# Kernel tuning notes

Hardware: AMD Instinct MI355X
Metric: run time of the kernel (lower is better)

Reference implementation:

```python
"""One inference step of a hybrid diffusion / flow-matching trunk (DEPTH layers) that serves two groups of requests with the same weights.

Even layers: parallel head groups [grouped-query attention with QK-norm and 2-D axial rotary | bidirectional HGRN2 gated linear recurrence]. They share one combined input projection, and their outputs are concatenated into one output projection.
Odd layers: bidirectional RWKV-7 time mixing.
Every layer is followed by a squared-ReLU MLP. Every sub-layer is pre-RMSNorm with adaLN shift/scale/gate from SiLU(c) for latent tokens or SiLU(c_ctx) for context tokens.
Context tokens read only context tokens. Latent tokens read their own latents plus all cached context tensors.

Inputs:
  x_prompt (BATCH, SEQ, D_MODEL)
  x_sample (DEC_BATCH, DEC_SEQ, D_MODEL)
  cache_attn_k, cache_attn_v (DEC_BATCH, N_EVEN, PAST_LEN, A_KV_HEADS, HEAD_DIM)
  state_hgrn_fwd, state_hgrn_bwd (DEC_BATCH, N_EVEN, B_HEADS, B_DK, B_DV)
  state_rwkv_fwd, state_rwkv_bwd (DEC_BATCH, N_ODD, C_HEADS, C_N, C_N)
  c (DEC_BATCH, D_MODEL), c_ctx (D_MODEL,), then the weights.
Returns the tuple:
  y_prompt (BATCH, SEQ, D_MODEL)
  y_sample (DEC_BATCH, DEC_SEQ, D_MODEL)
  new_attn_k, new_attn_v (BATCH, N_EVEN, SEQ, A_KV_HEADS, HEAD_DIM)
  new_hgrn_fwd, new_hgrn_bwd (BATCH, N_EVEN, B_HEADS, B_DK, B_DV)
  new_rwkv_fwd, new_rwkv_bwd (BATCH, N_ODD, C_HEADS, C_N, C_N)
"""
import jax
import jax.numpy as jnp
from jax import lax

D_MODEL = 1024
BATCH = 16
SEQ = 256
DEPTH = 2
DEC_BATCH = 8
DEC_SEQ = 1024
PAST_LEN = 256

GRID_W = 64
NORM_EPS = 1e-6
D_FF = 4 * D_MODEL
N_EVEN = (DEPTH + 1) // 2
N_ODD = DEPTH // 2

HEAD_DIM = 64
A_HEADS = 8
A_KV_HEADS = 2
A_WIDTH = A_HEADS * HEAD_DIM
A_KV_WIDTH = A_KV_HEADS * HEAD_DIM
Q_BLOCK = 128
ROPE_THETA = 10000.0
ATTN_SCALE = HEAD_DIM ** -0.5

B_HEADS = 8
B_DK = 64
B_DV = 64
B_FDIM = B_HEADS * B_DK
B_VDIM = B_HEADS * B_DV
B_CHUNK = 64

AB_SIZES = (A_WIDTH, A_KV_WIDTH, A_KV_WIDTH, B_FDIM, B_FDIM, B_FDIM, B_VDIM, B_VDIM)
AB_IN = A_WIDTH + 2 * A_KV_WIDTH + 3 * B_FDIM + 2 * B_VDIM
AB_OUT = A_WIDTH + B_VDIM

C_N = 64
C_HEADS = D_MODEL // C_N
DECAY_LORA = 64
AAA_LORA = 64
GATE_LORA = 128
LN_X_EPS = 64e-5


def rms_norm(x, w):
    xf = x.astype(jnp.float32)
    y = xf * lax.rsqrt(jnp.mean(xf * xf, axis=-1, keepdims=True) + NORM_EPS)
    return (y * w.astype(jnp.float32)).astype(x.dtype)


def adaln_vectors(cvec, w, b):
    m = jax.nn.silu(cvec) @ w + b
    return jnp.split(m[:, None, :], 6, axis=-1)


def modulate(h, shift, scale):
    return h * (1 + scale) + shift


def axial_rope_tables(n_tok):
    rows = n_tok // GRID_W
    row = jnp.repeat(jnp.arange(rows), GRID_W).astype(jnp.float32)
    col = jnp.tile(jnp.arange(GRID_W), rows).astype(jnp.float32)
    ax = HEAD_DIM // 2
    inv = ROPE_THETA ** (-jnp.arange(0, ax, 2, dtype=jnp.float32) / ax)
    ang = jnp.concatenate([row[:, None] * inv, col[:, None] * inv], axis=-1)
    return jnp.cos(ang), jnp.sin(ang)


def apply_rope(x, cos, sin):
    xf = x.astype(jnp.float32).reshape(x.shape[:-1] + (HEAD_DIM // 2, 2))
    x0, x1 = xf[..., 0], xf[..., 1]
    c = cos[None, :, None, :]
    s = sin[None, :, None, :]
    out = jnp.stack([x0 * c - x1 * s, x0 * s + x1 * c], axis=-1).reshape(x.shape)
    return out.astype(x.dtype)


def block_attention(q, k, v):
    bsz, n_q, n_h, hd = q.shape
    n_kv = k.shape[2]
    grp = n_h // n_kv
    n_blk = n_q // Q_BLOCK
    qb = jnp.moveaxis(q.reshape(bsz, n_blk, Q_BLOCK, n_kv, grp, hd), 1, 0)

    def one_block(q_blk):
        s = jnp.einsum('bqkgd,btkd->bkgqt', q_blk, k, preferred_element_type=jnp.float32) * ATTN_SCALE
        p = jax.nn.softmax(s, axis=-1).astype(v.dtype)
        return jnp.einsum('bkgqt,btkd->bqkgd', p, v)

    out = lax.map(one_block, qb)
    return jnp.moveaxis(out, 0, 1).reshape(bsz, n_q, n_h * hd)


def gla_chunkwise(q, log_f, k, v, s0):
    bsz, n_tok, n_h, dk = q.shape
    dv = v.shape[-1]
    n_c = n_tok // B_CHUNK
    q, log_f, k = (t.reshape(bsz, n_c, B_CHUNK, n_h, dk) for t in (q, log_f, k))
    v = v.reshape(bsz, n_c, B_CHUNK, n_h, dv)
    b = jnp.cumsum(log_f, axis=2)
    b_end = b[:, :, -1]
    q_dec = q * jnp.exp(b)
    k_inv = k * jnp.exp(-b)
    mask = jnp.tril(jnp.ones((B_CHUNK, B_CHUNK), dtype=bool))
    att = jnp.where(mask, jnp.einsum('bnchk,bnshk->bnhcs', q_dec, k_inv), 0.0)
    o_intra = jnp.einsum('bnhcs,bnshv->bnchv', att, v)
    k_end = k * jnp.exp(b_end[:, :, None] - b)
    ds = jnp.einsum('bnchk,bnchv->bnhkv', k_end, v)
    decay = jnp.exp(b_end)

    def step(s, inp):
        dec, d = inp
        return dec[..., None] * s + d, s

    s_final, s_start = lax.scan(step, s0.astype(jnp.float32), (jnp.moveaxis(decay, 1, 0), jnp.moveaxis(ds, 1, 0)))
    s_start = jnp.moveaxis(s_start, 0, 1)
    o_inter = jnp.einsum('bnchk,bnhkv->bnchv', q_dec, s_start)
    return (o_intra + o_inter).reshape(bsz, n_tok, n_h, dv), s_final


def even_mixer(h, w_in, w_out, q_norm, k_norm, lb, g_norm, ctx):
    bsz, n_tok, _ = h.shape
    offs = []
    acc = 0
    for size in AB_SIZES[:-1]:
        acc += size
        offs.append(acc)
    qa, ka, va, qb, fa, fb, vb, gb = jnp.split(h @ w_in, offs, axis=-1)
    qa = rms_norm(qa.reshape(bsz, n_tok, A_HEADS, HEAD_DIM), q_norm)
    ka = rms_norm(ka.reshape(bsz, n_tok, A_KV_HEADS, HEAD_DIM), k_norm)
    va = va.reshape(bsz, n_tok, A_KV_HEADS, HEAD_DIM)
    if ctx is None:
        keys, vals = ka, va
        s0_f = jnp.zeros((bsz, B_HEADS, B_DK, B_DV), jnp.float32)
        s0_b = s0_f
    else:
        ctx_k, ctx_v, s0_f, s0_b = ctx
        cos, sin = axial_rope_tables(n_tok)
        qa = apply_rope(qa, cos, sin)
        keys = jnp.concatenate([apply_rope(ka, cos, sin), ctx_k.astype(ka.dtype)], axis=1)
        vals = jnp.concatenate([va, ctx_v.astype(va.dtype)], axis=1)
    oa = block_attention(qa, keys, vals)
    lb = lb.reshape(B_HEADS, B_DK)

    def heads_b(t, d):
        return t.astype(jnp.float32).reshape(bsz, n_tok, B_HEADS, d)

    q = jax.nn.silu(heads_b(qb, B_DK))
    v = heads_b(vb, B_DV)
    f_f = lb + (1 - lb) * jax.nn.sigmoid(heads_b(fa, B_DK))
    f_b = lb + (1 - lb) * jax.nn.sigmoid(heads_b(fb, B_DK))
    o_f, s_f = gla_chunkwise(q, jnp.log(f_f), 1 - f_f, v, s0_f)
    o_b, s_b = gla_chunkwise(q[:, ::-1], jnp.log(f_b)[:, ::-1], (1 - f_b)[:, ::-1], v[:, ::-1], s0_b)
    o = rms_norm(o_f + o_b[:, ::-1], g_norm) * jax.nn.silu(heads_b(gb, B_DV))
    ob = o.reshape(bsz, n_tok, B_VDIM).astype(h.dtype)
    y = jnp.concatenate([oa, ob], axis=-1) @ w_out
    return y, (ka, va, s_f, s_b)


def token_shift(x):
    half = x.shape[-1] // 2
    xp = jnp.pad(x, ((0, 0), (1, 1), (0, 0)))
    shifted = jnp.concatenate([xp[:, :-2, :half], xp[:, 2:, half:]], axis=-1)
    return shifted - x


def rwkv7_scan(r, w, k, v, kk, a, s0):
    def step(s, inp):
        r_t, w_t, k_t, v_t, kk_t, a_t = inp
        sa = jnp.einsum('bhvk,bhk->bhv', s, -kk_t)
        s = s * w_t[:, :, None, :] + sa[..., None] * (kk_t * a_t)[:, :, None, :] + v_t[..., None] * k_t[:, :, None, :]
        return s, jnp.einsum('bhvk,bhk->bhv', s, r_t)

    xs = tuple(jnp.moveaxis(t, 1, 0) for t in (r, w, k, v, kk, a))
    s_fin, ys = lax.scan(step, s0.astype(jnp.float32), xs)
    return jnp.moveaxis(ys, 0, 1), s_fin


def odd_mixer(h, mix, wr, wk, wv, wo, w0, w1, w2, a0, a1, a2, g1, g2, k_k, k_a, r_k, ln_w, ln_b, ctx):
    bsz, n_tok, _ = h.shape

    def heads(t):
        return t.astype(jnp.float32).reshape(bsz, n_tok, C_HEADS, C_N)

    xx = token_shift(h)
    xr, xw, xk, xv, xa, xg = [h + xx * mix[i] for i in range(6)]
    r = heads(xr @ wr)
    k = heads(xk @ wk)
    v = heads(xv @ wv)
    g = jax.nn.sigmoid(xg @ g1) @ g2
    kk = k * k_k.astype(jnp.float32).reshape(C_HEADS, C_N)
    kk = kk * lax.rsqrt(jnp.maximum(jnp.sum(kk * kk, axis=-1, keepdims=True), 1e-24))
    k_a_h = k_a.astype(jnp.float32).reshape(C_HEADS, C_N)
    r_k_f = r_k.astype(jnp.float32)
    if ctx is None:
        s0_f = jnp.zeros((bsz, C_HEADS, C_N, C_N), jnp.float32)
        s0_b = s0_f
    else:
        s0_f, s0_b = ctx

    def direction(d, s0):
        w_log = -jax.nn.softplus(-(w0[d] + jnp.tanh(xw @ w1[d]) @ w2[d]).astype(jnp.float32)) - 0.5
        decay = heads(jnp.exp(-jnp.exp(w_log)))
        a = heads(jax.nn.sigmoid((a0[d] + (xa @ a1[d]) @ a2[d]).astype(jnp.float32)))
        kd = k * (1 + (a - 1) * k_a_h)
        seq = (r, decay, kd, v, kk, a)
        if d == 1:
            seq = tuple(t[:, ::-1] for t in seq)
        y, s_fin = rwkv7_scan(*seq, s0)
        if d == 1:
            y = y[:, ::-1]
        bonus = jnp.sum(r * kd * r_k_f, axis=-1, keepdims=True) * v
        return y, bonus, s_fin

    y_f, bonus_f, s_f = direction(0, s0_f)
    y_b, bonus_b, s_b = direction(1, s0_b)
    y = y_f + y_b
    mu = jnp.mean(y, axis=-1, keepdims=True)
    var = jnp.mean(jnp.square(y - mu), axis=-1, keepdims=True)
    yn = ((y - mu) * lax.rsqrt(var + LN_X_EPS)).reshape(bsz, n_tok, D_MODEL) * ln_w + ln_b
    out = (yn + (bonus_f + bonus_b).reshape(bsz, n_tok, D_MODEL)) * g
    return out.astype(h.dtype) @ wo, (s_f, s_b)


def sq_relu_mlp(h, w1, w2):
    return jnp.square(jax.nn.relu(h @ w1)) @ w2


def run_trunk(x, cvec, W, lb_all, cache):
    attn_k, attn_v, hg_f, hg_b, rw_f, rw_b = [], [], [], [], [], []
    for l in range(DEPTH):
        j = l // 2
        sh1, sc1, gt1, sh2, sc2, gt2 = adaln_vectors(cvec, W['ada_w'][l], W['ada_b'][l])
        h = modulate(rms_norm(x, W['norm1_w'][l]), sh1, sc1)
        if l % 2 == 0:
            ctx = None if cache is None else (cache['attn_k'][:, j], cache['attn_v'][:, j], cache['hgrn_fwd'][:, j], cache['hgrn_bwd'][:, j])
            y, (k_c, v_c, s_f, s_b) = even_mixer(h, W['ab_w_in'][j], W['ab_w_out'][j], W['attn_q_norm'][j], W['attn_k_norm'][j], lb_all[j], W['hgrn_g_norm'][j], ctx)
            attn_k.append(k_c)
            attn_v.append(v_c)
            hg_f.append(s_f)
            hg_b.append(s_b)
        else:
            ctx = None if cache is None else (cache['rwkv_fwd'][:, j], cache['rwkv_bwd'][:, j])
            y, (s_f, s_b) = odd_mixer(h, W['rwkv_mix'][j], W['rwkv_wr'][j], W['rwkv_wk'][j], W['rwkv_wv'][j], W['rwkv_wo'][j], W['rwkv_w0'][j], W['rwkv_w1'][j], W['rwkv_w2'][j], W['rwkv_a0'][j], W['rwkv_a1'][j], W['rwkv_a2'][j], W['rwkv_g1'][j], W['rwkv_g2'][j], W['rwkv_k_k'][j], W['rwkv_k_a'][j], W['rwkv_r_k'][j], W['rwkv_ln_w'][j], W['rwkv_ln_b'][j], ctx)
            rw_f.append(s_f)
            rw_b.append(s_b)
        x = x + gt1 * y
        h = modulate(rms_norm(x, W['norm2_w'][l]), sh2, sc2)
        x = x + gt2 * sq_relu_mlp(h, W['mlp_w1'][l], W['mlp_w2'][l])
    if cache is not None:
        return x, None
    return x, (jnp.stack(attn_k, axis=1), jnp.stack(attn_v, axis=1), jnp.stack(hg_f, axis=1), jnp.stack(hg_b, axis=1), jnp.stack(rw_f, axis=1), jnp.stack(rw_b, axis=1))


def setup_inputs(seed: int = 0) -> dict:
    key = jax.random.key(seed)
    keys = jax.random.split(key, 64)
    counter = [0]

    def nxt():
        kk = keys[counter[0]]
        counter[0] += 1
        return kk

    def nrm(shape, scale):
        return scale * jax.random.normal(nxt(), shape, jnp.float32)

    def unif(shape, lo, hi):
        return jax.random.uniform(nxt(), shape, jnp.float32, lo, hi)

    D = D_MODEL
    E, O, L = N_EVEN, N_ODD, DEPTH
    return {
        'x_prompt': nrm((BATCH, SEQ, D), 1.0),
        'x_sample': nrm((DEC_BATCH, DEC_SEQ, D), 1.0),
        'cache_attn_k': nrm((DEC_BATCH, E, PAST_LEN, A_KV_HEADS, HEAD_DIM), 1.0),
        'cache_attn_v': nrm((DEC_BATCH, E, PAST_LEN, A_KV_HEADS, HEAD_DIM), 1.0),
        'state_hgrn_fwd': nrm((DEC_BATCH, E, B_HEADS, B_DK, B_DV), 0.5),
        'state_hgrn_bwd': nrm((DEC_BATCH, E, B_HEADS, B_DK, B_DV), 0.5),
        'state_rwkv_fwd': nrm((DEC_BATCH, O, C_HEADS, C_N, C_N), 0.3),
        'state_rwkv_bwd': nrm((DEC_BATCH, O, C_HEADS, C_N, C_N), 0.3),
        'c': nrm((DEC_BATCH, D), 1.0),
        'c_ctx': nrm((D,), 1.0),
        'ada_w': nrm((L, D, 6 * D), 0.5 * D ** -0.5),
        'ada_b': nrm((L, 6 * D), 0.02),
        'norm1_w': 1.0 + nrm((L, D), 0.02),
        'norm2_w': 1.0 + nrm((L, D), 0.02),
        'ab_w_in': nrm((E, D, AB_IN), D ** -0.5),
        'ab_w_out': nrm((E, AB_OUT, D), AB_OUT ** -0.5),
        'attn_q_norm': 1.0 + nrm((E, HEAD_DIM), 0.02),
        'attn_k_norm': 1.0 + nrm((E, HEAD_DIM), 0.02),
        'hgrn_lb': nrm((E + 1, B_FDIM), 0.1),
        'hgrn_g_norm': 1.0 + nrm((E, B_DV), 0.02),
        'rwkv_mix': unif((O, 6, D), 0.0, 1.0),
        'rwkv_wr': nrm((O, D, D), D ** -0.5),
        'rwkv_wk': nrm((O, D, D), D ** -0.5),
        'rwkv_wv': nrm((O, D, D), D ** -0.5),
        'rwkv_wo': nrm((O, D, D), D ** -0.5),
        'rwkv_w0': unif((O, 2, D), -4.0, -1.0),
        'rwkv_w1': nrm((O, 2, D, DECAY_LORA), D ** -0.5),
        'rwkv_w2': nrm((O, 2, DECAY_LORA, D), 0.1 * DECAY_LORA ** -0.5),
        'rwkv_a0': nrm((O, 2, D), 0.1),
        'rwkv_a1': nrm((O, 2, D, AAA_LORA), D ** -0.5),
        'rwkv_a2': nrm((O, 2, AAA_LORA, D), AAA_LORA ** -0.5),
        'rwkv_g1': nrm((O, D, GATE_LORA), D ** -0.5),
        'rwkv_g2': nrm((O, GATE_LORA, D), GATE_LORA ** -0.5),
        'rwkv_k_k': 0.85 + nrm((O, D), 0.05),
        'rwkv_k_a': 1.0 + nrm((O, D), 0.05),
        'rwkv_r_k': nrm((O, C_HEADS, C_N), 0.1),
        'rwkv_ln_w': 1.0 + nrm((O, D), 0.02),
        'rwkv_ln_b': nrm((O, D), 0.02),
        'mlp_w1': nrm((L, D, D_FF), D ** -0.5),
        'mlp_w2': nrm((L, D_FF, D), D_FF ** -0.5),
    }


def reference(x_prompt, x_sample, cache_attn_k, cache_attn_v, state_hgrn_fwd, state_hgrn_bwd, state_rwkv_fwd, state_rwkv_bwd, c, c_ctx, ada_w, ada_b, norm1_w, norm2_w, ab_w_in, ab_w_out, attn_q_norm, attn_k_norm, hgrn_lb, hgrn_g_norm, rwkv_mix, rwkv_wr, rwkv_wk, rwkv_wv, rwkv_wo, rwkv_w0, rwkv_w1, rwkv_w2, rwkv_a0, rwkv_a1, rwkv_a2, rwkv_g1, rwkv_g2, rwkv_k_k, rwkv_k_a, rwkv_r_k, rwkv_ln_w, rwkv_ln_b, mlp_w1, mlp_w2):
    W = dict(ada_w=ada_w, ada_b=ada_b, norm1_w=norm1_w, norm2_w=norm2_w, ab_w_in=ab_w_in, ab_w_out=ab_w_out, attn_q_norm=attn_q_norm, attn_k_norm=attn_k_norm, hgrn_g_norm=hgrn_g_norm, rwkv_mix=rwkv_mix, rwkv_wr=rwkv_wr, rwkv_wk=rwkv_wk, rwkv_wv=rwkv_wv, rwkv_wo=rwkv_wo, rwkv_w0=rwkv_w0, rwkv_w1=rwkv_w1, rwkv_w2=rwkv_w2, rwkv_a0=rwkv_a0, rwkv_a1=rwkv_a1, rwkv_a2=rwkv_a2, rwkv_g1=rwkv_g1, rwkv_g2=rwkv_g2, rwkv_k_k=rwkv_k_k, rwkv_k_a=rwkv_k_a, rwkv_r_k=rwkv_r_k, rwkv_ln_w=rwkv_ln_w, rwkv_ln_b=rwkv_ln_b, mlp_w1=mlp_w1, mlp_w2=mlp_w2)
    lb_all = jnp.cumsum(jax.nn.softmax(hgrn_lb.astype(jnp.float32), axis=0), axis=0)
    y_prompt, ctx_new = run_trunk(x_prompt, c_ctx[None, :], W, lb_all, None)
    new_attn_k, new_attn_v, new_hgrn_fwd, new_hgrn_bwd, new_rwkv_fwd, new_rwkv_bwd = ctx_new
    cache = dict(attn_k=cache_attn_k, attn_v=cache_attn_v, hgrn_fwd=state_hgrn_fwd, hgrn_bwd=state_hgrn_bwd, rwkv_fwd=state_rwkv_fwd, rwkv_bwd=state_rwkv_bwd)
    y_sample, _ = run_trunk(x_sample, c, W, lb_all, cache)
    return (y_prompt, y_sample, new_attn_k, new_attn_v, new_hgrn_fwd, new_hgrn_bwd, new_rwkv_fwd, new_rwkv_bwd)
```

## Files before the change

kernel.hip:

```cpp
#include <hip/hip_runtime.h>
#include <hip/hip_cooperative_groups.h>
#include <stdint.h>
#include <string.h>
#include <stdio.h>
namespace cg = cooperative_groups;

#ifndef ONE_LAUNCH
#define ONE_LAUNCH 1
#endif

typedef unsigned short bf16_t;
typedef short bf16x8 __attribute__((ext_vector_type(8)));
typedef float f32x4 __attribute__((ext_vector_type(4)));
typedef float f32x16 __attribute__((ext_vector_type(16)));
typedef float f32x2 __attribute__((ext_vector_type(2)));

#define NT 256
#define NTOK 12288
#define NP 4096
#define NPHASES 18
#ifndef ONLY_PHASE
#define ONLY_PHASE -1
#endif

struct TJob { const float* src; bf16_t* dst; int K, N, tile0, pad; };

struct Params {
  const float *x_prompt, *x_sample, *cache_k, *cache_v, *hg_f0, *hg_b0, *rw_f0, *rw_b0, *c, *c_ctx;
  const float *ada_w, *ada_b, *norm1_w, *norm2_w, *q_norm, *k_norm, *hgrn_lb, *g_norm;
  const float *mix, *w0, *a0, *k_k, *k_a, *r_k, *ln_w, *ln_b;
  float *X, *out_k, *out_v, *out_hf, *out_hb, *out_rf, *out_rb;
  bf16_t *w_in_t, *w_out_t, *wr_t, *wk_t, *wv_t, *wo_t, *w1cat_t, *a1cat_t, *g1_t, *w2_t, *a2_t, *g2_t, *mlp1_t, *mlp2_t;
  float* MOD;
  bf16_t* H;
  bf16_t *Qbuf, *Kp, *Ks, *Vtp, *Vts, *HG, *AO, *U;
  float *OF, *OB;
  bf16_t *R, *Kx, *Vx, *LW, *LA, *LG, *E0, *E1, *A0, *A1, *ZO;
  float* BS;
  unsigned* bar;
  TJob jobs[20];
  int njobs, ntiles;
};

__device__ __forceinline__ unsigned pk_bf16(float lo, float hi) { unsigned r; asm("v_cvt_pk_bf16_f32 %0, %1, %2" : "=v"(r) : "v"(lo), "v"(hi)); return r; }
__device__ __forceinline__ bf16_t f2bf(float v) { return (bf16_t)(pk_bf16(v, 0.f) & 0xffffu); }
__device__ __forceinline__ float bf2f(bf16_t v) { return __uint_as_float(((unsigned)v) << 16); }
__device__ __forceinline__ float bflo(unsigned u) { return __uint_as_float(u << 16); }
__device__ __forceinline__ float bfhi(unsigned u) { return __uint_as_float(u & 0xffff0000u); }
__device__ __forceinline__ float sigmoidf_(float x) { return 1.f / (1.f + __expf(-x)); }
__device__ __forceinline__ float siluf_(float x) { return x / (1.f + __expf(-x)); }
__device__ __forceinline__ float wave_sum(float v) {
#pragma unroll
  for (int o = 32; o >= 1; o >>= 1) v += __shfl_xor(v, o);
  return v;
}
__device__ __forceinline__ float quad_sum(float v) {
  v += __int_as_float(__builtin_amdgcn_update_dpp(0, __float_as_int(v), 0xB1, 0xF, 0xF, true));
  v += __int_as_float(__builtin_amdgcn_update_dpp(0, __float_as_int(v), 0x4E, 0xF, 0xF, true));
  return v;
}
__device__ __forceinline__ float oct_sum(float v) {
  v += __int_as_float(__builtin_amdgcn_update_dpp(0, __float_as_int(v), 0xB1, 0xF, 0xF, true));
  v += __int_as_float(__builtin_amdgcn_update_dpp(0, __float_as_int(v), 0x4E, 0xF, 0xF, true));
  v += __int_as_float(__builtin_amdgcn_update_dpp(0, __float_as_int(v), 0x141, 0xF, 0xF, true));
  return v;
}
__device__ __forceinline__ int mod_index(int row) { return row < NP ? 0 : 1 + ((row - NP) >> 10); }

__device__ __forceinline__ void ada_item(const Params& p, int it, char* smem) {
  const int tid = threadIdx.x;
  float* sil = (float*)smem;
  for (int i = tid; i < 9 * 1024; i += NT) {
    int n = i >> 10, k = i & 1023;
    float cv = n == 0 ? p.c_ctx[k] : p.c[(n - 1) * 1024 + k];
    sil[i] = siluf_(cv);
  }
  __syncthreads();
  const int gcol = it * 64, l = gcol / 6144, j = gcol % 6144;
  const int c4 = tid & 15, ks = tid >> 4;
  const float* wp = p.ada_w + (size_t)l * 1024 * 6144 + (size_t)(ks * 64) * 6144 + j + c4 * 4;
  float acc[9][4];
#pragma unroll
  for (int n = 0; n < 9; ++n) { acc[n][0] = 0.f; acc[n][1] = 0.f; acc[n][2] = 0.f; acc[n][3] = 0.f; }
#pragma unroll 4
  for (int k = 0; k < 64; ++k) {
    const float4 w = *(const float4*)(wp + (size_t)k * 6144);
#pragma unroll
    for (int n = 0; n < 9; ++n) {
      const float s = sil[n * 1024 + ks * 64 + k];
      acc[n][0] += s * w.x; acc[n][1] += s * w.y; acc[n][2] += s * w.z; acc[n][3] += s * w.w;
    }
  }
  __syncthreads();
  float* red = (float*)smem;
#pragma unroll
  for (int n = 0; n < 9; ++n)
#pragma unroll
    for (int q = 0; q < 4; ++q) red[(ks * 9 + n) * 64 + c4 * 4 + q] = acc[n][q];
  __syncthreads();
  for (int o = tid; o < 576; o += NT) {
    const int n = o >> 6, cc = o & 63;
    float s = 0.f;
#pragma unroll
    for (int k2 = 0; k2 < 16; ++k2) s += red[(k2 * 9 + n) * 64 + cc];
    s += p.ada_b[l * 6144 + j + cc];
    p.MOD[(size_t)(l * 9 + n) * 6144 + j + cc] = s;
  }
}

__device__ __forceinline__ void transpose_item(const Params& p, int tix, char* smem) {
  const int tid = threadIdx.x;
  int j = 0;
  while (j + 1 < p.njobs && tix >= p.jobs[j + 1].tile0) ++j;
  const float* src = p.jobs[j].src; bf16_t* dst = p.jobs[j].dst;
  const int K = p.jobs[j].K, N = p.jobs[j].N, lt = tix - p.jobs[j].tile0;
  const int ntn = N >> 6, tk = lt / ntn, tn = lt % ntn;
  float* tile = (float*)smem;
#pragma unroll
  for (int i = 0; i < 4; ++i) {
    const int r = (tid >> 4) + 16 * i, c4 = tid & 15;
    const float4 v = *(const float4*)(src + (size_t)(tk * 64 + r) * N + tn * 64 + c4 * 4);
    float* t = tile + r * 65 + c4 * 4;
    t[0] = v.x; t[1] = v.y; t[2] = v.z; t[3] = v.w;
  }
  __syncthreads();
  const int n = tid >> 2, kc = (tid & 3) * 16;
  unsigned w[8];
#pragma unroll
  for (int i = 0; i < 8; ++i) w[i] = pk_bf16(tile[(kc + 2 * i) * 65 + n], tile[(kc + 2 * i + 1) * 65 + n]);
  uint4* d = (uint4*)(dst + (size_t)(tn * 64 + n) * K + tk * 64 + kc);
  d[0] = make_uint4(w[0], w[1], w[2], w[3]);
  d[1] = make_uint4(w[4], w[5], w[6], w[7]);
}

__device__ __forceinline__ void cache_item(const Params& p, int ci) {
  const int tid = threadIdx.x;
  const int base = (ci & 31) * 8192;
  for (int e = tid; e < 8192; e += NT) {
    const int idx = base + e;
    const int d = idx & 63, kvh = (idx >> 6) & 1, pp = (idx >> 7) & 255, b = idx >> 15;
    if (ci < 32) p.Ks[((size_t)(b * 2 + kvh) * 1280 + 1024 + pp) * 64 + d] = f2bf(p.cache_k[idx]);
    else p.Vts[((size_t)(b * 2 + kvh) * 64 + d) * 1280 + 1024 + pp] = f2bf(p.cache_v[idx]);
  }
}

__device__ __forceinline__ void phase0(const Params& p, char* smem) {
  const int n_ada = 192, n_tr = p.ntiles, n_cc = 64;
  const int total = n_ada + n_tr + n_cc;
  for (int it = blockIdx.x; it < total; it += gridDim.x) {
    if (it < n_ada) ada_item(p, it, smem);
    else if (it < n_ada + n_tr) transpose_item(p, it - n_ada, smem);
    else cache_item(p, it - n_ada - n_tr);
    __syncthreads();
  }
}

__device__ __forceinline__ void prenorm_phase(const Params& p, int layer, int which, bool from_input) {
  const int wave = threadIdx.x >> 6, lane = threadIdx.x & 63;
  const float* nw = (which ? p.norm2_w : p.norm1_w) + layer * 1024;
  for (int row = blockIdx.x * 4 + wave; row < NTOK; row += gridDim.x * 4) {
    const float* xr = from_input ? (row < NP ? p.x_prompt + (size_t)row * 1024 : p.x_sample + (size_t)(row - NP) * 1024)
                                 : p.X + (size_t)row * 1024;
    float4 v[4]; float ss = 0.f;
#pragma unroll
    for (int i = 0; i < 4; ++i) { v[i] = *(const float4*)(xr + i * 256 + lane * 4); ss += v[i].x * v[i].x + v[i].y * v[i].y + v[i].z * v[i].z + v[i].w * v[i].w; }
    ss = wave_sum(ss);
    const float rstd = rsqrtf(ss * (1.f / 1024.f) + 1e-6f);
    const float* md = p.MOD + (size_t)(layer * 9 + mod_index(row)) * 6144;
    const float* sh = md + (which ? 3 : 0) * 1024; const float* sc = md + (which ? 4 : 1) * 1024;
#pragma unroll
    for (int i = 0; i < 4; ++i) {
      const int c = i * 256 + lane * 4;
      const float4 w4 = *(const float4*)(nw + c), s4 = *(const float4*)(sh + c), c4 = *(const float4*)(sc + c);
      const float h0 = v[i].x * rstd * w4.x * (1.f + c4.x) + s4.x, h1 = v[i].y * rstd * w4.y * (1.f + c4.y) + s4.y;
      const float h2 = v[i].z * rstd * w4.z * (1.f + c4.z) + s4.z, h3 = v[i].w * rstd * w4.w * (1.f + c4.w) + s4.w;
      *(uint2*)(p.H + (size_t)row * 1024 + c) = make_uint2(pk_bf16(h0, h1), pk_bf16(h2, h3));
    }
  }
}

struct ALoadPlain {
  const bf16_t* A; int lda;
  __device__ __forceinline__ uint4 operator()(int row, int k) const { return *(const uint4*)(A + (size_t)row * lda + k); }
};
struct ALoadShift {
  const bf16_t* H; const float* mix;
  __device__ __forceinline__ uint4 operator()(int row, int k) const {
    const uint4 h = *(const uint4*)(H + (size_t)row * 1024 + k);
    int tl, T;
    if (row < NP) { tl = row & 255; T = 256; } else { tl = (row - NP) & 1023; T = 1024; }
    uint4 s = make_uint4(0, 0, 0, 0);
    if (k < 512) { if (tl > 0) s = *(const uint4*)(H + (size_t)(row - 1) * 1024 + k); }
    else { if (tl < T - 1) s = *(const uint4*)(H + (size_t)(row + 1) * 1024 + k); }
    const float4 m0 = *(const float4*)(mix + k), m1 = *(const float4*)(mix + k + 4);
    uint4 o;
    { float a = bflo(h.x), b = bfhi(h.x); o.x = pk_bf16(a + (bflo(s.x) - a) * m0.x, b + (bfhi(s.x) - b) * m0.y); }
    { float a = bflo(h.y), b = bfhi(h.y); o.y = pk_bf16(a + (bflo(s.y) - a) * m0.z, b + (bfhi(s.y) - b) * m0.w); }
    { float a = bflo(h.z), b = bfhi(h.z); o.z = pk_bf16(a + (bflo(s.z) - a) * m1.x, b + (bfhi(s.z) - b) * m1.y); }
    { float a = bflo(h.w), b = bfhi(h.w); o.w = pk_bf16(a + (bflo(s.w) - a) * m1.z, b + (bfhi(s.w) - b) * m1.w); }
    return o;
  }
};

template <class AL, class EP>
__device__ __forceinline__ void gemm_tile(const AL& al, const bf16_t* __restrict__ Bt, int K, int tm, int tn, const EP& ep, char* smem) {
  const int tid = threadIdx.x, lane = tid & 63, wid = tid >> 6, wm = wid >> 1, wn = wid & 1;
  const int fr = lane & 15, fq = lane >> 4;
  char* sA = smem; char* sB = smem + 32768;
  f32x4 acc[4][4];
#pragma unroll
  for (int a = 0; a < 4; ++a)
#pragma unroll
    for (int b = 0; b < 4; ++b) acc[a][b] = (f32x4){0.f, 0.f, 0.f, 0.f};
  uint4 pa[4], pb[4];
  const int nk = K >> 6;
  const int cr0 = tid >> 3, cc = tid & 7;
  const int soff = cr0 * 128 + ((cc ^ ((cr0 >> 1) & 7)) << 4);
  const bf16_t* bp = Bt + (size_t)(tn * 128 + cr0) * K + cc * 8;
#define GLOAD(kt) do { _Pragma("unroll") for (int i = 0; i < 4; ++i) { pa[i] = al(tm * 128 + cr0 + 32 * i, (kt) * 64 + cc * 8); pb[i] = *(const uint4*)(bp + (size_t)(32 * i) * K + (kt) * 64); } } while (0)
#define SSTORE(buf) do { _Pragma("unroll") for (int i = 0; i < 4; ++i) { *(uint4*)(sA + (buf) * 16384 + soff + i * 4096) = pa[i]; *(uint4*)(sB + (buf) * 16384 + soff + i * 4096) = pb[i]; } } while (0)
  GLOAD(0); SSTORE(0); __syncthreads();
  for (int kt = 0; kt < nk; ++kt) {
    const int buf = kt & 1;
    if (kt + 1 < nk) GLOAD(kt + 1);
#pragma unroll
    for (int kk = 0; kk < 2; ++kk) {
      bf16x8 af[4], bfr[4];
#pragma unroll
      for (int mi = 0; mi < 4; ++mi) { const int r = wm * 64 + mi * 16 + fr, c = kk * 4 + fq; af[mi] = *(const bf16x8*)(sA + buf * 16384 + r * 128 + ((c ^ ((r >> 1) & 7)) << 4)); }
#pragma unroll
      for (int ni = 0; ni < 4; ++ni) { const int r = wn * 64 + ni * 16 + fr, c = kk * 4 + fq; bfr[ni] = *(const bf16x8*)(sB + buf * 16384 + r * 128 + ((c ^ ((r >> 1) & 7)) << 4)); }
#pragma unroll
      for (int mi = 0; mi < 4; ++mi)
#pragma unroll
        for (int ni = 0; ni < 4; ++ni) acc[mi][ni] = __builtin_amdgcn_mfma_f32_16x16x32_bf16(bfr[ni], af[mi], acc[mi][ni], 0, 0, 0);
    }
    if (kt + 1 < nk) SSTORE(buf ^ 1);
    __syncthreads();
  }
#undef GLOAD
#undef SSTORE
  ep(acc, tm * 128 + wm * 64, tn * 128 + wn * 64, lane);
}

#define LAS3 __attribute__((address_space(3)))
template <class EP>
__device__ __forceinline__ void gemm_tile_glds(const bf16_t* __restrict__ A, int lda, const bf16_t* __restrict__ Bt, int K, int tm, int tn, const EP& ep, char* smem) {
  const int tid = threadIdx.x, lane = tid & 63, wid = __builtin_amdgcn_readfirstlane(tid >> 6), wm = wid >> 1, wn = wid & 1;
  const int fr = lane & 15, fq = lane >> 4;
  f32x4 acc[4][4];
#pragma unroll
  for (int a = 0; a < 4; ++a)
#pragma unroll
    for (int b = 0; b < 4; ++b) acc[a][b] = (f32x4){0.f, 0.f, 0.f, 0.f};
  const int nk = K >> 6;
  const int lr = lane >> 3, c0 = (lane & 7) ^ (lr >> 1);
  const bf16_t* pa = A + (size_t)(tm * 128 + wid * 32 + lr) * lda;
  const bf16_t* pb = Bt + (size_t)(tn * 128 + wid * 32 + lr) * K;
#define GLDS(kt, buf) do { _Pragma("unroll") for (int i = 0; i < 4; ++i) { const int cc_ = (c0 ^ ((i & 1) << 2)) * 8 + (kt) * 64; \
    __builtin_amdgcn_global_load_lds((const unsigned*)(pa + (size_t)(i * 8) * lda + cc_), (LAS3 unsigned*)(smem + (buf) * 16384 + (wid * 4 + i) * 1024), 16, 0, 0); \
    __builtin_amdgcn_global_load_lds((const unsigned*)(pb + (size_t)(i * 8) * K + cc_), (LAS3 unsigned*)(smem + 32768 + (buf) * 16384 + (wid * 4 + i) * 1024), 16, 0, 0); } } while (0)
  GLDS(0, 0);
  asm volatile("s_waitcnt vmcnt(0)" ::: "memory");
  __syncthreads();
  for (int kt = 0; kt < nk; ++kt) {
    const int buf = kt & 1;
    bf16x8 af[2][4], bfr[2][4];
#pragma unroll
    for (int kk = 0; kk < 2; ++kk) {
#pragma unroll
      for (int mi = 0; mi < 4; ++mi) { const int r = wm * 64 + mi * 16 + fr, c = kk * 4 + fq; af[kk][mi] = *(const bf16x8*)(smem + buf * 16384 + r * 128 + ((c ^ ((r >> 1) & 7)) << 4)); }
#pragma unroll
      for (int ni = 0; ni < 4; ++ni) { const int r = wn * 64 + ni * 16 + fr, c = kk * 4 + fq; bfr[kk][ni] = *(const bf16x8*)(smem + 32768 + buf * 16384 + r * 128 + ((c ^ ((r >> 1) & 7)) << 4)); }
    }
    asm volatile("s_waitcnt lgkmcnt(0)" ::: "memory");
    if (kt + 1 < nk) GLDS(kt + 1, buf ^ 1);
#pragma unroll
    for (int kk = 0; kk < 2; ++kk)
#pragma unroll
      for (int mi = 0; mi < 4; ++mi)
#pragma unroll
        for (int ni = 0; ni < 4; ++ni) acc[mi][ni] = __builtin_amdgcn_mfma_f32_16x16x32_bf16(bfr[kk][ni], af[kk][mi], acc[mi][ni], 0, 0, 0);
    asm volatile("s_waitcnt vmcnt(0)" ::: "memory");
    __syncthreads();
  }
#undef GLDS
  ep(acc, tm * 128 + wm * 64, tn * 128 + wn * 64, lane);
}

struct EpiWin {
  const Params* pp;
  __device__ __forceinline__ void operator()(f32x4 (&acc)[4][4], int row0, int col0, int lane) const {
    const Params& p = *pp;
    const int fr = lane & 15, fq = lane >> 4;
    const bool sample = row0 >= NP;
    if (col0 < 640) {
      const bool isq = col0 < 512;
      const float* nw = isq ? p.q_norm : p.k_norm;
      float nwv[4][4];
#pragma unroll
      for (int ni = 0; ni < 4; ++ni)
#pragma unroll
        for (int j = 0; j < 4; ++j) nwv[ni][j] = nw[ni * 16 + fq * 4 + j];
#pragma unroll
      for (int mi = 0; mi < 4; ++mi) {
        const int row = row0 + mi * 16 + fr;
        float ss = 0.f;
#pragma unroll
        for (int ni = 0; ni < 4; ++ni)
#pragma unroll
          for (int j = 0; j < 4; ++j) ss += acc[mi][ni][j] * acc[mi][ni][j];
        ss += __shfl_xor(ss, 16); ss += __shfl_xor(ss, 32);
        const float rn = rsqrtf(ss * (1.f / 64.f) + 1e-6f);
        float y[4][4];
#pragma unroll
        for (int ni = 0; ni < 4; ++ni)
#pragma unroll
          for (int j = 0; j < 4; ++j) y[ni][j] = acc[mi][ni][j] * rn * nwv[ni][j];
        if (!sample && !isq) {
          const int kvh = (col0 - 512) >> 6;
#pragma unroll
          for (int ni = 0; ni < 4; ++ni) *(f32x4*)(p.out_k + (size_t)row * 128 + kvh * 64 + ni * 16 + fq * 4) = (f32x4){y[ni][0], y[ni][1], y[ni][2], y[ni][3]};
        }
        if (sample) {
          const int tl = (row - NP) & 1023;
          const float rp = (float)(tl >> 6), cp = (float)(tl & 63);
#pragma unroll
          for (int ni = 0; ni < 4; ++ni)
#pragma unroll
            for (int jp = 0; jp < 2; ++jp) {
              const int i = (ni * 16 + fq * 4 + jp * 2) >> 1;
              const float pos = i < 16 ? rp : cp;
              const float inv = exp2f(-(float)(i & 15) * 0.83048202372184058696f);
              const float ang = pos * inv;
              const float s = __sinf(ang), c = __cosf(ang);
              const float x0 = y[ni][2 * jp], x1 = y[ni][2 * jp + 1];
              y[ni][2 * jp] = x0 * c - x1 * s; y[ni][2 * jp + 1] = x0 * s + x1 * c;
            }
        }
        if (isq) {
          const float qs = 0.125f * 1.44269504088896f;
#pragma unroll
          for (int ni = 0; ni < 4; ++ni)
            *(uint2*)(p.Qbuf + (size_t)row * 512 + col0 + ni * 16 + fq * 4) = make_uint2(pk_bf16(y[ni][0] * qs, y[ni][1] * qs), pk_bf16(y[ni][2] * qs, y[ni][3] * qs));
        } else {
          const int kvh = (col0 - 512) >> 6;
          bf16_t* kd;
          if (!sample) kd = p.Kp + ((size_t)((row >> 8) * 2 + kvh) * 256 + (row & 255)) * 64;
          else kd = p.Ks + ((size_t)(((row - NP) >> 10) * 2 + kvh) * 1280 + ((row - NP) & 1023)) * 64;
#pragma unroll
          for (int ni = 0; ni < 4; ++ni)
            *(uint2*)(kd + ni * 16 + fq * 4) = make_uint2(pk_bf16(y[ni][0], y[ni][1]), pk_bf16(y[ni][2], y[ni][3]));
        }
      }
    } else if (col0 < 768) {
      const int kvh = (col0 - 640) >> 6;
#pragma unroll
      for (int mi = 0; mi < 4; ++mi) {
        const int row = row0 + mi * 16 + fr;
#pragma unroll
        for (int ni = 0; ni < 4; ++ni) {
          const int d0 = ni * 16 + fq * 4;
          if (!sample) {
            *(f32x4*)(p.out_v + (size_t)row * 128 + kvh * 64 + d0) = acc[mi][ni];
            bf16_t* vd = p.Vtp + ((size_t)((row >> 8) * 2 + kvh) * 64 + d0) * 256 + (row & 255);
#pragma unroll
            for (int j = 0; j < 4; ++j) vd[j * 256] = f2bf(acc[mi][ni][j]);
          } else {
            bf16_t* vd = p.Vts + ((size_t)(((row - NP) >> 10) * 2 + kvh) * 64 + d0) * 1280 + ((row - NP) & 1023);
#pragma unroll
            for (int j = 0; j < 4; ++j) vd[j * 1280] = f2bf(acc[mi][ni][j]);
          }
        }
      }
    } else {
      const int c0 = col0 - 768, seg = c0 >> 9;
      float oml[4][4];
      if (seg == 1 || seg == 2) {
#pragma unroll
        for (int ni = 0; ni < 4; ++ni)
#pragma unroll
          for (int j = 0; j < 4; ++j) { const int c = (c0 & 511) + ni * 16 + fq * 4 + j; oml[ni][j] = 1.f / (1.f + __expf(p.hgrn_lb[c] - p.hgrn_lb[512 + c])); }
      }
#pragma unroll
      for (int mi = 0; mi < 4; ++mi) {
        const int row = row0 + mi * 16 + fr;
#pragma unroll
        for (int ni = 0; ni < 4; ++ni) {
          float o[4];
#pragma unroll
          for (int j = 0; j < 4; ++j) {
            const float v = acc[mi][ni][j];
            if (seg == 0 || seg == 4) o[j] = siluf_(v);
            else if (seg == 3) o[j] = v;
            else o[j] = oml[ni][j] * sigmoidf_(-v);
          }
          *(uint2*)(p.HG + (size_t)row * 2560 + c0 + ni * 16 + fq * 4) = make_uint2(pk_bf16(o[0], o[1]), pk_bf16(o[2], o[3]));
        }
      }
    }
  }
};

struct EpiResid {
  const Params* pp; int layer, gidx; bool from_input; bool dry = false;
  __device__ __forceinline__ void operator()(f32x4 (&acc)[4][4], int row0, int col0, int lane) const {
    const Params& p = *pp;
    if (dry && p.njobs >= 0) return;
    const int fr = lane & 15, fq = lane >> 4;
    const float* gt = p.MOD + (size_t)(layer * 9 + mod_index(row0)) * 6144 + gidx * 1024;
#pragma unroll
    for (int mi = 0; mi < 4; ++mi) {
      const int row = row0 + mi * 16 + fr;
      const float* base = from_input ? (row < NP ? p.x_prompt + (size_t)row * 1024 : p.x_sample + (size_t)(row - NP) * 1024) : p.X + (size_t)row * 1024;
#pragma unroll
      for (int ni = 0; ni < 4; ++ni) {
        const int col = col0 + ni * 16 + fq * 4;
        const f32x4 b = *(const f32x4*)(base + col), g = *(const f32x4*)(gt + col);
        *(f32x4*)(p.X + (size_t)row * 1024 + col) = b + g * acc[mi][ni];
      }
    }
  }
};

template <int ACT>
struct EpiAct {
  bf16_t* O; int ldo; const float* bias;
  __device__ __forceinline__ void operator()(f32x4 (&acc)[4][4], int row0, int col0, int lane) const {
    const int fr = lane & 15, fq = lane >> 4;
#pragma unroll
    for (int ni = 0; ni < 4; ++ni) {
      const int col = col0 + ni * 16 + fq * 4;
      f32x4 bv = (f32x4){0.f, 0.f, 0.f, 0.f};
      if (ACT >= 4) bv = *(const f32x4*)(bias + col);
#pragma unroll
      for (int mi = 0; mi < 4; ++mi) {
        const int row = row0 + mi * 16 + fr;
        float o[4];
#pragma unroll
        for (int j = 0; j < 4; ++j) {
          const float v = acc[mi][ni][j] + bv[j];
          if (ACT == 0) o[j] = v;
          else if (ACT == 1) { const float r = fmaxf(v, 0.f); o[j] = r * r; }
          else if (ACT == 2) o[j] = 1.f - 2.f / (1.f + __expf(2.f * v));
          else if (ACT == 3 || ACT == 5) o[j] = sigmoidf_(v);
          else o[j] = 0.60653065971263342f * sigmoidf_(v);
        }
        *(uint2*)(O + (size_t)row * ldo + col) = make_uint2(pk_bf16(o[0], o[1]), pk_bf16(o[2], o[3]));
      }
    }
  }
};

struct EpiRwkvOut {
  const Params* pp;
  __device__ __forceinline__ void operator()(f32x4 (&acc)[4][4], int row0, int col0, int lane) const {
    const Params& p = *pp;
    const int fr = lane & 15, fq = lane >> 4, h = col0 >> 6;
#pragma unroll
    for (int mi = 0; mi < 4; ++mi) {
      const int row = row0 + mi * 16 + fr;
      float y[4][4]; float s = 0.f;
#pragma unroll
      for (int ni = 0; ni < 4; ++ni) {
        const size_t idx = (size_t)row * 1024 + col0 + ni * 16 + fq * 4;
        const uint2 a = *(const uint2*)(p.E0 + idx), b = *(const uint2*)(p.E1 + idx);
        y[ni][0] = bflo(a.x) + bflo(b.x); y[ni][1] = bfhi(a.x) + bfhi(b.x); y[ni][2] = bflo(a.y) + bflo(b.y); y[ni][3] = bfhi(a.y) + bfhi(b.y);
        s += (y[ni][0] + y[ni][1]) + (y[ni][2] + y[ni][3]);
      }
      s += __shfl_xor(s, 16); s += __shfl_xor(s, 32);
      const float mu = s * (1.f / 64.f);
      float q = 0.f;
#pragma unroll
      for (int ni = 0; ni < 4; ++ni)
#pragma unroll
        for (int j = 0; j < 4; ++j) { const float d = y[ni][j] - mu; q += d * d; }
      q += __shfl_xor(q, 16); q += __shfl_xor(q, 32);
      const float rs = rsqrtf(q * (1.f / 64.f) + 64e-5f);
      const float bs = p.BS[(size_t)row * 16 + h] + p.BS[(size_t)NTOK * 16 + (size_t)row * 16 + h];
#pragma unroll
      for (int ni = 0; ni < 4; ++ni) {
        const int col = col0 + ni * 16 + fq * 4;
        const size_t idx = (size_t)row * 1024 + col;
        const uint2 vv = *(const uint2*)(p.Vx + idx);
        const f32x4 lw = *(const f32x4*)(p.ln_w + col), lb = *(const f32x4*)(p.ln_b + col);
        const float v0 = bflo(vv.x), v1 = bfhi(vv.x), v2 = bflo(vv.y), v3 = bfhi(vv.y);
        const float o0 = ((y[ni][0] - mu) * rs * lw[0] + lb[0] + bs * v0) * acc[mi][ni][0];
        const float o1 = ((y[ni][1] - mu) * rs * lw[1] + lb[1] + bs * v1) * acc[mi][ni][1];
        const float o2 = ((y[ni][2] - mu) * rs * lw[2] + lb[2] + bs * v2) * acc[mi][ni][2];
        const float o3 = ((y[ni][3] - mu) * rs * lw[3] + lb[3] + bs * v3) * acc[mi][ni][3];
        *(uint2*)(p.ZO + idx) = make_uint2(pk_bf16(o0, o1), pk_bf16(o2, o3));
      }
    }
  }
};

template <class EP>
__device__ __forceinline__ void gemm_phase(const ALoadPlain& al, const bf16_t* Bt, int K, int ntn, const EP& ep, char* smem) {
  const int nunits = (NTOK / 128) * ntn;
  for (int u = blockIdx.x; u < nunits; u += gridDim.x) gemm_tile_glds(al.A, al.lda, Bt, K, u / ntn, u % ntn, ep, smem);
}

__device__ __forceinline__ void attn_item(const Params& p, int grp, int b, int h, int qb, char* smem) {
  const int tid = threadIdx.x, lane = tid & 63, wid = tid >> 6, qi = lane & 31, g = lane >> 5;
  const int Tk = grp ? 1280 : 256, kvh = h >> 2;
  const int rowbase = grp ? NP + b * 1024 + qb * 128 : b * 256 + qb * 128;
  const bf16_t* Kg = grp ? p.Ks + (size_t)(b * 2 + kvh) * 1280 * 64 : p.Kp + (size_t)(b * 2 + kvh) * 256 * 64;
  const bf16_t* Vg = grp ? p.Vts + (size_t)(b * 2 + kvh) * 64 * 1280 : p.Vtp + (size_t)(b * 2 + kvh) * 64 * 256;
  const int qrow = rowbase + wid * 32 + qi;
  bf16x8 Qf[4];
#pragma unroll
  for (int s = 0; s < 4; ++s) Qf[s] = *(const bf16x8*)(p.Qbuf + (size_t)qrow * 512 + h * 64 + s * 16 + g * 8);
  f32x16 O[2];
#pragma unroll
  for (int i = 0; i < 16; ++i) { O[0][i] = 0.f; O[1][i] = 0.f; }
  float m_run = -1e30f, l_run = 0.f;
  char* sK = smem; char* sV = smem + 16384;
  const int r0 = tid >> 3, c = tid & 7;
  uint4 pk[2], pv[2];
  const int ntile = Tk >> 6;
#define ALOAD(kt) do { _Pragma("unroll") for (int i = 0; i < 2; ++i) { const int r = r0 + 32 * i; pk[i] = *(const uint4*)(Kg + (size_t)((kt) * 64 + r) * 64 + c * 8); pv[i] = *(const uint4*)(Vg + (size_t)r * Tk + (kt) * 64 + c * 8); } } while (0)
#define ASTORE(buf) do { _Pragma("unroll") for (int i = 0; i < 2; ++i) { const int r = r0 + 32 * i; \
      *(uint4*)(sK + (buf) * 8192 + r * 128 + ((c ^ ((r >> 1) & 7)) << 4)) = pk[i]; \
      const int f = (r >> 1) & 15; \
      *(uint2*)(sV + (buf) * 8192 + r * 128 + (((2 * c) ^ f) << 3)) = make_uint2(pv[i].x, pv[i].y); \
      *(uint2*)(sV + (buf) * 8192 + r * 128 + (((2 * c + 1) ^ f) << 3)) = make_uint2(pv[i].z, pv[i].w); } } while (0)
  ALOAD(0); ASTORE(0); __syncthreads();
  for (int kt = 0; kt < ntile; ++kt) {
    const int buf = kt & 1;
    if (kt + 1 < ntile) ALOAD(kt + 1);
    f32x16 S[2];
#pragma unroll
    for (int t2 = 0; t2 < 2; ++t2) {
#pragma unroll
      for (int i = 0; i < 16; ++i) S[t2][i] = 0.f;
#pragma unroll
      for (int s = 0; s < 4; ++s) {
        const int r = t2 * 32 + qi, cc = 2 * s + g;
        const bf16x8 Kf = *(const bf16x8*)(sK + buf * 8192 + r * 128 + ((cc ^ ((r >> 1) & 7)) << 4));
        S[t2] = __builtin_amdgcn_mfma_f32_32x32x16_bf16(Kf, Qf[s], S[t2], 0, 0, 0);
      }
    }
    float mx = S[0][0];
#pragma unroll
    for (int i = 0; i < 16; ++i) { mx = fmaxf(mx, S[0][i]); mx = fmaxf(mx, S[1][i]); }
    mx = fmaxf(mx, __shfl_xor(mx, 32));
    const float m_new = fmaxf(m_run, mx);
    const float alpha = exp2f(m_run - m_new);
    float ls = 0.f;
#pragma unroll
    for (int i = 0; i < 16; ++i) { S[0][i] = exp2f(S[0][i] - m_new); S[1][i] = exp2f(S[1][i] - m_new); ls += S[0][i] + S[1][i]; }
    l_run = l_run * alpha + ls; m_run = m_new;
#pragma unroll
    for (int i = 0; i < 16; ++i) { O[0][i] *= alpha; O[1][i] *= alpha; }
#pragma unroll
    for (int t2 = 0; t2 < 2; ++t2)
#pragma unroll
      for (int sp = 0; sp < 2; ++sp) {
        union { bf16x8 v; unsigned u[4]; } Pf;
#pragma unroll
        for (int e = 0; e < 4; ++e) Pf.u[e] = pk_bf16(S[t2][8 * sp + 2 * e], S[t2][8 * sp + 2 * e + 1]);
#pragma unroll
        for (int ds = 0; ds < 2; ++ds) {
          const int d = ds * 32 + qi, f = (d >> 1) & 15, u1 = 8 * t2 + 4 * sp + g;
          union { bf16x8 v; uint2 u[2]; } Vf;
          Vf.u[0] = *(const uint2*)(sV + buf * 8192 + d * 128 + ((u1 ^ f) << 3));
          Vf.u[1] = *(const uint2*)(sV + buf * 8192 + d * 128 + (((u1 + 2) ^ f) << 3));
          O[ds] = __builtin_amdgcn_mfma_f32_32x32x16_bf16(Vf.v, Pf.v, O[ds], 0, 0, 0);
        }
      }
    if (kt + 1 < ntile) ASTORE(buf ^ 1);
    __syncthreads();
  }
#undef ALOAD
#undef ASTORE
  const float l = l_run + __shfl_xor(l_run, 32);
  const float inv = 1.f / l;
#pragma unroll
  for (int ds = 0; ds < 2; ++ds)
#pragma unroll
    for (int bq = 0; bq < 4; ++bq) {
      const int d0 = ds * 32 + 8 * bq + 4 * g;
      *(uint2*)(p.AO + (size_t)qrow * 1024 + h * 64 + d0) =
          make_uint2(pk_bf16(O[ds][4 * bq] * inv, O[ds][4 * bq + 1] * inv), pk_bf16(O[ds][4 * bq + 2] * inv, O[ds][4 * bq + 3] * inv));
    }
}

__device__ __forceinline__ void hgrn_item(const Params& p, int grp, int b, int h, int dir, int half, char* smem) {
  const int tid = threadIdx.x, v = half * 32 + (tid >> 3), ks = tid & 7;
  const int T = grp ? 1024 : 256, rowbase = grp ? NP + b * 1024 : b * 256;
  f32x2 S2[4];
  if (grp) {
    const float* s0 = (dir ? p.hg_b0 : p.hg_f0) + (size_t)(b * 8 + h) * 4096;
#pragma unroll
    for (int i = 0; i < 4; ++i) S2[i] = (f32x2){s0[(ks * 8 + 2 * i) * 64 + v], s0[(ks * 8 + 2 * i + 1) * 64 + v]};
  } else {
#pragma unroll
    for (int i = 0; i < 4; ++i) S2[i] = (f32x2){0.f, 0.f};
  }
  float* obuf = (float*)(smem + 32768);
  const int lt = tid >> 4, lc = (tid & 15) * 4;
  const int kfseg = dir ? 1024 : 512;
  uint2 rq, rk, rv;
  const int nch = T >> 4;
#define HLOAD(cix) do { const int ts = (cix) * 16 + lt; const int tok = dir ? T - 1 - ts : ts; const bf16_t* src = p.HG + (size_t)(rowbase + tok) * 2560 + h * 64 + lc; \
    rq = *(const uint2*)(src); rk = *(const uint2*)(src + kfseg); rv = *(const uint2*)(src + 1536); } while (0)
#define HSTORE(buf) do { float* B = (float*)(smem + (buf) * 16384) + lt * 64 + lc; \
    const float k0 = bflo(rk.x), k1 = bfhi(rk.x), k2 = bflo(rk.y), k3 = bfhi(rk.y); \
    *(float4*)(B) = make_float4(1.f - k0, 1.f - k1, 1.f - k2, 1.f - k3); *(float4*)(B + 1024) = make_float4(k0, k1, k2, k3); \
    *(float4*)(B + 2048) = make_float4(bflo(rq.x), bfhi(rq.x), bflo(rq.y), bfhi(rq.y)); *(float4*)(B + 3072) = make_float4(bflo(rv.x), bfhi(rv.x), bflo(rv.y), bfhi(rv.y)); } while (0)
  HLOAD(0); HSTORE(0); __syncthreads();
  float* OD = dir ? p.OB : p.OF;
  for (int cix = 0; cix < nch; ++cix) {
    const int buf = cix & 1;
    if (cix + 1 < nch) HLOAD(cix + 1);
    const float* B = (const float*)(smem + buf * 16384);
    float* ob = obuf + buf * 512;
#pragma unroll 4
    for (int t = 0; t < 16; ++t) {
      const float* Bt = B + t * 64 + ks * 8;
      const float vv = B[3072 + t * 64 + v];
      const f32x2 vvv = (f32x2){vv, vv};
      f32x2 o0 = (f32x2){0.f, 0.f}, o1 = (f32x2){0.f, 0.f};
#pragma unroll
      for (int q = 0; q < 2; ++q) {
        const float4 f4 = *(const float4*)(Bt + q * 4), k4 = *(const float4*)(Bt + 1024 + q * 4), q4 = *(const float4*)(Bt + 2048 + q * 4);
        S2[2 * q] = S2[2 * q] * (f32x2){f4.x, f4.y} + vvv * (f32x2){k4.x, k4.y};
        S2[2 * q + 1] = S2[2 * q + 1] * (f32x2){f4.z, f4.w} + vvv * (f32x2){k4.z, k4.w};
        o0 = S2[2 * q] * (f32x2){q4.x, q4.y} + o0; o1 = S2[2 * q + 1] * (f32x2){q4.z, q4.w} + o1;
      }
      const f32x2 os = o0 + o1;
      const float o = oct_sum(os.x + os.y);
      if (ks == 0) ob[t * 32 + (tid >> 3)] = o;
    }
    if (cix + 1 < nch) HSTORE(buf ^ 1);
    __syncthreads();
    if (tid < 128) {
      const int ft = tid >> 3, fc = (tid & 7) * 4;
      const int ts = cix * 16 + ft; const int tok = dir ? T - 1 - ts : ts;
      *(float4*)(OD + (size_t)(rowbase + tok) * 512 + h * 64 + half * 32 + fc) = *(const float4*)(ob + ft * 32 + fc);
    }
  }
#undef HLOAD
#undef HSTORE
  if (!grp) {
    float* so = (dir ? p.out_hb : p.out_hf) + (size_t)(b * 8 + h) * 4096;
#pragma unroll
    for (int i = 0; i < 4; ++i) { so[(ks * 8 + 2 * i) * 64 + v] = S2[i].x; so[(ks * 8 + 2 * i + 1) * 64 + v] = S2[i].y; }
  }
}

__device__ __forceinline__ void mix0_phase(const Params& p, char* smem) {
  for (int it = blockIdx.x; it < 1536; it += gridDim.x) {
    const bool is_h = it < 256 || (it >= 768 && it < 1280);
    if (is_h) {
      const int grp = it < 256 ? 1 : 0, a = grp ? it : it - 768;
      hgrn_item(p, grp, a >> 5, (a >> 2) & 7, (a >> 1) & 1, a & 1, smem);
    } else {
      const int grp = it < 768 ? 1 : 0, a = grp ? it - 256 : it - 1280;
      const int b = grp ? a >> 6 : a >> 4, h = grp ? (a >> 3) & 7 : (a >> 1) & 7, qb = grp ? a & 7 : a & 1;
      attn_item(p, grp, b, h, qb, smem);
    }
    __syncthreads();
  }
}

__device__ __forceinline__ void hgrn_combine_phase(const Params& p) {
  const int gid = blockIdx.x * NT + threadIdx.x, l16 = gid & 15;
  const int ngroups = NTOK * 8;
  for (int grp = gid >> 4; grp < ngroups; grp += (gridDim.x * NT) >> 4) {
    const int row = grp >> 3, h = grp & 7;
    const size_t o = (size_t)row * 512 + h * 64 + l16 * 4;
    const float4 a = *(const float4*)(p.OF + o), b = *(const float4*)(p.OB + o);
    const float y0 = a.x + b.x, y1 = a.y + b.y, y2 = a.z + b.z, y3 = a.w + b.w;
    float ss = y0 * y0 + y1 * y1 + y2 * y2 + y3 * y3;
    ss += __shfl_xor(ss, 1); ss += __shfl_xor(ss, 2); ss += __shfl_xor(ss, 4); ss += __shfl_xor(ss, 8);
    const float rn = rsqrtf(ss * (1.f / 64.f) + 1e-6f);
    const float4 gn = *(const float4*)(p.g_norm + l16 * 4);
    const uint2 gt = *(const uint2*)(p.HG + (size_t)row * 2560 + 2048 + h * 64 + l16 * 4);
    *(uint2*)(p.AO + (size_t)row * 1024 + 512 + h * 64 + l16 * 4) =
        make_uint2(pk_bf16(y0 * rn * gn.x * bflo(gt.x), y1 * rn * gn.y * bfhi(gt.x)), pk_bf16(y2 * rn * gn.z * bflo(gt.y), y3 * rn * gn.w * bfhi(gt.y)));
  }
}

__device__ __forceinline__ void rwkv_item(const Params& p, int grp, int b, int h, int dir, char* smem, bool dry = false) {
  const bool wr = !(dry && p.njobs >= 0);
  const int tid = threadIdx.x, lane = tid & 63, wid = tid >> 6, v = tid >> 2, ks = tid & 3;
  const int T = grp ? 1024 : 256, rowbase = grp ? NP + b * 1024 : b * 256;
  const int vp = tid >> 3, k8 = tid & 7;
  f32x2 Sa[4], Sb[4];
  if (grp) {
    const float* s0 = (dir ? p.rw_b0 : p.rw_f0) + ((size_t)(b * 16 + h) * 64 + vp) * 64 + k8 * 8;
#pragma unroll
    for (int q = 0; q < 2; ++q) {
      const float4 t = *(const float4*)(s0 + q * 4), u = *(const float4*)(s0 + 2048 + q * 4);
      Sa[2 * q] = (f32x2){t.x, t.y}; Sa[2 * q + 1] = (f32x2){t.z, t.w}; Sb[2 * q] = (f32x2){u.x, u.y}; Sb[2 * q + 1] = (f32x2){u.z, u.w};
    }
  } else {
#pragma unroll
    for (int i = 0; i < 4; ++i) { Sa[i] = (f32x2){0.f, 0.f}; Sb[i] = (f32x2){0.f, 0.f}; }
  }
  const bf16_t* E = dir ? p.E1 : p.E0; const bf16_t* A = dir ? p.A1 : p.A0; bf16_t* Y = dir ? p.E1 : p.E0;
  const float kkc = p.k_k[h * 64 + lane], kac = p.k_a[h * 64 + lane], rkc = p.r_k[h * 64 + lane];
  float* BSd = p.BS + (size_t)dir * NTOK * 16;
  float* ybuf = (float*)(smem + 49152);
  float rg[4][5];
  const int nch = T >> 4;
  const int lt = tid >> 4, lc = (tid & 15) * 4;
#define RLOAD(cix) do { _Pragma("unroll") for (int i = 0; i < 4; ++i) { const int ts = (cix) * 16 + wid * 4 + i; const int tok = dir ? T - 1 - ts : ts; \
    const size_t idx = (size_t)(rowbase + tok) * 1024 + h * 64 + lane; \
    rg[i][0] = bf2f(p.R[idx]); rg[i][1] = bf2f(p.Kx[idx]); rg[i][2] = bf2f(p.Vx[idx]); rg[i][3] = bf2f(E[idx]); rg[i][4] = bf2f(A[idx]); } } while (0)
#define RSTORE(cix, buf) do { _Pragma("unroll") for (int i = 0; i < 4; ++i) { const int tl_ = wid * 4 + i; const int ts = (cix) * 16 + tl_; const int tok = dir ? T - 1 - ts : ts; \
    const float r_ = rg[i][0], k_ = rg[i][1], v_ = rg[i][2], e_ = rg[i][3], a_ = rg[i][4]; \
    const float kx = k_ * kkc; const float ssq = wave_sum(kx * kx); const float kk = kx * rsqrtf(fmaxf(ssq, 1e-24f)); \
    const float kd = k_ * (1.f + (a_ - 1.f) * kac); const float bsum = wave_sum(r_ * kd * rkc); \
    float* B = (float*)(smem + (buf) * 24576) + tl_ * 64 + lane; \
    B[0] = __expf(-e_); B[1024] = kk; B[2048] = kk * a_; B[3072] = kd; B[4096] = r_; B[5120] = v_; \
    if (lane == 0 && wr) BSd[(size_t)(rowbase + tok) * 16 + h] = bsum; } } while (0)
  RLOAD(0); RSTORE(0, 0); __syncthreads();
  for (int cix = 0; cix < nch; ++cix) {
    const int buf = cix & 1;
    if (cix + 1 < nch) RLOAD(cix + 1);
    const float* B = (const float*)(smem + buf * 24576);
    float* yb = ybuf + buf * 1024;
#pragma unroll 4
    for (int t = 0; t < 16; ++t) {
      const float* Bt = B + t * 64 + k8 * 8;
      const float va = B[5120 + t * 64 + vp], vb = B[5120 + t * 64 + vp + 32];
      f32x2 w2[4], kk2[4];
#pragma unroll
      for (int q = 0; q < 2; ++q) {
        const float4 w4 = *(const float4*)(Bt + q * 4), k4 = *(const float4*)(Bt + 1024 + q * 4);
        w2[2 * q] = (f32x2){w4.x, w4.y}; w2[2 * q + 1] = (f32x2){w4.z, w4.w};
        kk2[2 * q] = (f32x2){k4.x, k4.y}; kk2[2 * q + 1] = (f32x2){k4.z, k4.w};
      }
      const f32x2 sa_a = (Sa[0] * kk2[0] + Sa[1] * kk2[1]) + (Sa[2] * kk2[2] + Sa[3] * kk2[3]);
      const f32x2 sa_b = (Sb[0] * kk2[0] + Sb[1] * kk2[1]) + (Sb[2] * kk2[2] + Sb[3] * kk2[3]);
      const float saa = -oct_sum(sa_a.x + sa_a.y), sab = -oct_sum(sa_b.x + sa_b.y);
      const f32x2 saav = (f32x2){saa, saa}, sabv = (f32x2){sab, sab}, vav = (f32x2){va, va}, vbv = (f32x2){vb, vb};
      f32x2 ya = (f32x2){0.f, 0.f}, yb2 = (f32x2){0.f, 0.f};
#pragma unroll
      for (int q = 0; q < 2; ++q) {
        const float4 ka = *(const float4*)(Bt + 2048 + q * 4), kd = *(const float4*)(Bt + 3072 + q * 4), r4 = *(const float4*)(Bt + 4096 + q * 4);
        const f32x2 ka0 = (f32x2){ka.x, ka.y}, ka1 = (f32x2){ka.z, ka.w}, kd0 = (f32x2){kd.x, kd.y}, kd1 = (f32x2){kd.z, kd.w};
        const f32x2 r0 = (f32x2){r4.x, r4.y}, r1 = (f32x2){r4.z, r4.w};
        Sa[2 * q] = Sa[2 * q] * w2[2 * q] + (vav * kd0 + saav * ka0); Sa[2 * q + 1] = Sa[2 * q + 1] * w2[2 * q + 1] + (vav * kd1 + saav * ka1);
        Sb[2 * q] = Sb[2 * q] * w2[2 * q] + (vbv * kd0 + sabv * ka0); Sb[2 * q + 1] = Sb[2 * q + 1] * w2[2 * q + 1] + (vbv * kd1 + sabv * ka1);
        ya = Sa[2 * q] * r0 + ya; ya = Sa[2 * q + 1] * r1 + ya;
        yb2 = Sb[2 * q] * r0 + yb2; yb2 = Sb[2 * q + 1] * r1 + yb2;
      }
      const float y_a = oct_sum(ya.x + ya.y), y_b = oct_sum(yb2.x + yb2.y);
      if (k8 == 0) { yb[t * 64 + vp] = y_a; yb[t * 64 + vp + 32] = y_b; }
    }
    if (cix + 1 < nch) RSTORE(cix + 1, buf ^ 1);
    __syncthreads();
    {
      const int ts = cix * 16 + lt; const int tok = dir ? T - 1 - ts : ts;
      const float4 yy = *(const float4*)(yb + lt * 64 + lc);
      if (wr) *(uint2*)(Y + (size_t)(rowbase + tok) * 1024 + h * 64 + lc) = make_uint2(pk_bf16(yy.x, yy.y), pk_bf16(yy.z, yy.w));
    }
  }
#undef RLOAD
#undef RSTORE
  if (!grp && wr) {
    float* so = (dir ? p.out_rb : p.out_rf) + ((size_t)(b * 16 + h) * 64 + vp) * 64 + k8 * 8;
#pragma unroll
    for (int q = 0; q < 2; ++q) {
      *(float4*)(so + q * 4) = make_float4(Sa[2 * q].x, Sa[2 * q].y, Sa[2 * q + 1].x, Sa[2 * q + 1].y);
      *(float4*)(so + 2048 + q * 4) = make_float4(Sb[2 * q].x, Sb[2 * q].y, Sb[2 * q + 1].x, Sb[2 * q + 1].y);
    }
  }
}

__device__ __forceinline__ void rwkv_scan_phase(const Params& p, char* smem, bool dry = false) {
  const int G = gridDim.x;
  if (G >= 512) {
    if (blockIdx.x < 256) { const int a = blockIdx.x; rwkv_item(p, 1, a >> 5, (a >> 1) & 15, a & 1, smem, dry); }
    else for (int a = blockIdx.x - 256; a < 512; a += G - 256) { rwkv_item(p, 0, a >> 5, (a >> 1) & 15, a & 1, smem, dry); __syncthreads(); }
  } else {
    for (int it = blockIdx.x; it < 768; it += G) {
      const int grp = it < 256 ? 1 : 0, a = grp ? it : it - 256;
      rwkv_item(p, grp, a >> 5, (a >> 1) & 15, a & 1, smem, dry);
      __syncthreads();
    }
  }
}

__device__ __forceinline__ void rwkv_proj_phase(const Params& p, char* smem) {
  const int nunits = 96 * 27;
  for (int u = blockIdx.x; u < nunits; u += gridDim.x) {
    const int tm = u / 27, s = u % 27;
    if (s < 8) { ALoadShift al{p.H, p.mix + 0 * 1024}; EpiAct<0> ep{p.R, 1024, nullptr}; gemm_tile(al, p.wr_t, 1024, tm, s, ep, smem); }
    else if (s < 16) { ALoadShift al{p.H, p.mix + 2 * 1024}; EpiAct<0> ep{p.Kx, 1024, nullptr}; gemm_tile(al, p.wk_t, 1024, tm, s - 8, ep, smem); }
    else if (s < 24) { ALoadShift al{p.H, p.mix + 3 * 1024}; EpiAct<0> ep{p.Vx, 1024, nullptr}; gemm_tile(al, p.wv_t, 1024, tm, s - 16, ep, smem); }
    else if (s == 24) { ALoadShift al{p.H, p.mix + 1 * 1024}; EpiAct<2> ep{p.LW, 128, nullptr}; gemm_tile(al, p.w1cat_t, 1024, tm, 0, ep, smem); }
    else if (s == 25) { ALoadShift al{p.H, p.mix + 4 * 1024}; EpiAct<0> ep{p.LA, 128, nullptr}; gemm_tile(al, p.a1cat_t, 1024, tm, 0, ep, smem); }
    else { ALoadShift al{p.H, p.mix + 5 * 1024}; EpiAct<3> ep{p.LG, 128, nullptr}; gemm_tile(al, p.g1_t, 1024, tm, 0, ep, smem); }
  }
}
__device__ __forceinline__ void rwkv_lora2_phase(const Params& p, char* smem) {
  const int nunits = 96 * 32;
  for (int u = blockIdx.x; u < nunits; u += gridDim.x) {
    const int tm = u >> 5, s = u & 31, which = s >> 3, tn = s & 7;
    const int d = which & 1;
    if (which < 2) { ALoadPlain al{p.LW + d * 64, 128}; EpiAct<4> ep{d ? p.E1 : p.E0, 1024, p.w0 + d * 1024}; gemm_tile_glds(al.A, al.lda, p.w2_t + (size_t)d * 65536, 64, tm, tn, ep, smem); }
    else { ALoadPlain al{p.LA + d * 64, 128}; EpiAct<5> ep{d ? p.A1 : p.A0, 1024, p.a0 + d * 1024}; gemm_tile_glds(al.A, al.lda, p.a2_t + (size_t)d * 65536, 64, tm, tn, ep, smem); }
  }
}


#define XB_TMO      128
#define XB_XCNT(j)  (256  + 64 * (j))
#define XB_XSUB(j)  (1280 + 64 * (j))
#define XB_XGEN(j)  (2304 + 64 * (j))
#define XB_TOP      3328
#define XB_TOPGEN   3392
#define XCD_BAR_WORDS 3456
#define XB_SPIN_CAP (1u << 22)
#define LAS __attribute__((address_space(3)))
__device__ __forceinline__ unsigned xb_ld(unsigned* p)              { return __hip_atomic_load(p, __ATOMIC_RELAXED, __HIP_MEMORY_SCOPE_AGENT); }
__device__ __forceinline__ unsigned xb_add(unsigned* p, unsigned v) { return __hip_atomic_fetch_add(p, v, __ATOMIC_RELAXED, __HIP_MEMORY_SCOPE_AGENT); }
__device__ __forceinline__ unsigned xb_xcc_id() { return (unsigned)__builtin_amdgcn_s_getreg((3 << 11) | 20) & 0xFu; }
#define XB_SPIN(cond, bar) do { unsigned _sp = 0; while (cond) { __builtin_amdgcn_s_sleep(1); \
    if ((++_sp & 255u) == 0u) { if (xb_ld(&(bar)[XB_TMO])) break; if (_sp > XB_SPIN_CAP) { atomicAdd(&(bar)[XB_TMO], 1u); break; } } } } while (0)
struct XcdBarrier { unsigned* bar; unsigned x; volatile LAS unsigned* st; };
__device__ __forceinline__ XcdBarrier xcd_barrier_post(unsigned* bar, volatile LAS unsigned* st) {
    XcdBarrier b; b.bar = bar; b.x = xb_xcc_id(); b.st = st;
    if (threadIdx.x == 0) (void)xb_add(&bar[XB_XCNT(b.x)], 1u);
    return b;
}
__device__ __forceinline__ void xcd_barrier_complete(unsigned* bar, unsigned x, unsigned& nloc, unsigned& nx) {
    const unsigned G = gridDim.x * gridDim.y * gridDim.z;
    unsigned sum, cnt, mine, sp = 0u;
    for (;;) {
        sum = 0u; cnt = 0u; mine = 0u;
#pragma unroll
        for (unsigned j = 0; j < 16; ++j) { const unsigned c = xb_ld(&bar[XB_XCNT(j)]); sum += c; cnt += (c > 0u) ? 1u : 0u; mine = (j == x) ? c : mine; }
        if (sum == G) break;
        __builtin_amdgcn_s_sleep(1);
        if ((++sp & 255u) == 0u) { if (xb_ld(&bar[XB_TMO])) break; if (sp > XB_SPIN_CAP) { atomicAdd(&bar[XB_TMO], 1u); break; } }
    }
    nloc = mine > 0u ? mine : 1u; nx = cnt > 0u ? cnt : 1u;
}
__device__ __forceinline__ void xcd_barrier(const XcdBarrier& b) {
    asm volatile("s_waitcnt vmcnt(0)" ::: "memory");
    __syncthreads();
    if (threadIdx.x == 0) {
        unsigned* bar = b.bar;
        __builtin_amdgcn_s_waitcnt(0);
        unsigned nloc = b.st[0], nx = b.st[1];
        if (nloc == 0u) { xcd_barrier_complete(bar, b.x, nloc, nx); b.st[0] = nloc; b.st[1] = nx; }
        const unsigned old = xb_add(&bar[XB_XSUB(b.x)], 1u);
        const unsigned gen = old / nloc;
        if (old + 1u == (gen + 1u) * nloc) {
            __builtin_amdgcn_fence(__ATOMIC_RELEASE, "agent");
            asm volatile("s_waitcnt vmcnt(0)" ::: "memory");
            const unsigned og = xb_add(&bar[XB_TOP], 1u);
            const unsigned tg = og / nx;
            if (og + 1u == (tg + 1u) * nx) xb_add(&bar[XB_TOPGEN], 1u);
            else XB_SPIN(xb_ld(&bar[XB_TOPGEN]) == tg, bar);
            __builtin_amdgcn_fence(__ATOMIC_ACQUIRE, "agent");
            xb_add(&bar[XB_XGEN(b.x)], 1u);
            asm volatile("s_waitcnt vmcnt(0)" ::: "memory");
        } else {
            XB_SPIN(xb_ld(&bar[XB_XGEN(b.x)]) == gen, bar);
            __builtin_amdgcn_fence(__ATOMIC_ACQUIRE, "agent");
            asm volatile("s_waitcnt vmcnt(0)" ::: "memory");
        }
    }
    __syncthreads();
}

__device__ __forceinline__ void run_phase(const Params& p, int ph, char* smem, bool dry = false) {
  switch (ph) {
    case 0: if (ONLY_PHASE < 0 || ONLY_PHASE == 0) phase0(p, smem); break;
    case 1: if (ONLY_PHASE < 0 || ONLY_PHASE == 1) prenorm_phase(p, 0, 0, true); break;
    case 2: if (ONLY_PHASE < 0 || ONLY_PHASE == 2) { ALoadPlain al{p.H, 1024}; EpiWin ep{&p}; gemm_phase(al, p.w_in_t, 1024, 26, ep, smem); } break;
    case 3: if (ONLY_PHASE < 0 || ONLY_PHASE == 3) mix0_phase(p, smem); break;
    case 4: if (ONLY_PHASE < 0 || ONLY_PHASE == 4) hgrn_combine_phase(p); break;
    case 5: if (ONLY_PHASE < 0 || ONLY_PHASE == 5) { ALoadPlain al{p.AO, 1024}; EpiResid ep{&p, 0, 2, true}; gemm_phase(al, p.w_out_t, 1024, 8, ep, smem); } break;
    case 6: if (ONLY_PHASE < 0 || ONLY_PHASE == 6) prenorm_phase(p, 0, 1, false); break;
    case 7: if (ONLY_PHASE < 0 || ONLY_PHASE == 7) { ALoadPlain al{p.H, 1024}; EpiAct<1> ep{p.U, 4096, nullptr}; gemm_phase(al, p.mlp1_t, 1024, 32, ep, smem); } break;
    case 8: if (ONLY_PHASE < 0 || ONLY_PHASE == 8) { ALoadPlain al{p.U, 4096}; EpiResid ep{&p, 0, 5, false, dry}; gemm_phase(al, p.mlp2_t, 4096, 8, ep, smem); } break;
    case 9: if (ONLY_PHASE < 0 || ONLY_PHASE == 9) prenorm_phase(p, 1, 0, false); break;
    case 10: if (ONLY_PHASE < 0 || ONLY_PHASE == 10) rwkv_proj_phase(p, smem); break;
    case 11: if (ONLY_PHASE < 0 || ONLY_PHASE == 11) rwkv_lora2_phase(p, smem); break;
    case 12: if (ONLY_PHASE < 0 || ONLY_PHASE == 12) rwkv_scan_phase(p, smem, dry); break;
    case 13: if (ONLY_PHASE < 0 || ONLY_PHASE == 13) { ALoadPlain al{p.LG, 128}; EpiRwkvOut ep{&p}; gemm_phase(al, p.g2_t, 128, 8, ep, smem); } break;
    case 14: if (ONLY_PHASE < 0 || ONLY_PHASE == 14) { ALoadPlain al{p.ZO, 1024}; EpiResid ep{&p, 1, 2, false, dry}; gemm_phase(al, p.wo_t, 1024, 8, ep, smem); } break;
    case 15: if (ONLY_PHASE < 0 || ONLY_PHASE == 15) prenorm_phase(p, 1, 1, false); break;
    case 16: if (ONLY_PHASE < 0 || ONLY_PHASE == 16) { ALoadPlain al{p.H, 1024}; EpiAct<1> ep{p.U, 4096, nullptr}; gemm_phase(al, p.mlp1_t + (size_t)4096 * 1024, 1024, 32, ep, smem); } break;
    case 17: if (ONLY_PHASE < 0 || ONLY_PHASE == 17) { ALoadPlain al{p.U, 4096}; EpiResid ep{&p, 1, 5, false, dry}; gemm_phase(al, p.mlp2_t + (size_t)4096 * 1024, 4096, 8, ep, smem); } break;
    default: break;
  }
}

__global__ void __launch_bounds__(NT, 2) fwd_kernel(const Params p_unused, int ph_lo, int ph_hi) {
  const Params& p = *(const Params*)__builtin_amdgcn_kernarg_segment_ptr();
  __shared__ __attribute__((aligned(16))) char smem[65536];
  __shared__ uint4 xb_words;
  if (threadIdx.x == 0) xb_words = make_uint4(0u, 0u, 0u, 0u);
  __syncthreads();
  XcdBarrier xb = xcd_barrier_post(p.bar, (volatile LAS unsigned*)&xb_words);
  if (ph_hi < 0) cg::this_grid().sync();
#ifndef PROBE_MASK
#define PROBE_MASK 0
#endif
#ifndef PROBE_DRY
#define PROBE_DRY 0
#endif
#define PHASE(n) if (ph_lo <= n && n < ph_hi) { if ((PROBE_MASK >> n) & 1) { run_phase(p, n, smem); xcd_barrier(xb); } if ((PROBE_DRY >> n) & 1) { run_phase(p, n, smem, true); xcd_barrier(xb); } run_phase(p, n, smem); if (n + 1 < ph_hi) xcd_barrier(xb); }
  PHASE(0) PHASE(1) PHASE(2) PHASE(3) PHASE(4) PHASE(5) PHASE(6) PHASE(7) PHASE(8) PHASE(9)
  PHASE(10) PHASE(11) PHASE(12) PHASE(13) PHASE(14) PHASE(15) PHASE(16) PHASE(17)
#undef PHASE
}

extern "C" void kernel_launch(void* const* d_in, const int* in_sizes, int n_in, void* d_out, int out_size, void* d_ws, size_t ws_size, hipStream_t stream) {
  Params p; memset(&p, 0, sizeof(p));
  auto F = [&](int i) { return (const float*)d_in[i]; };
  p.x_prompt = F(0); p.x_sample = F(1); p.cache_k = F(2); p.cache_v = F(3); p.hg_f0 = F(4); p.hg_b0 = F(5); p.rw_f0 = F(6); p.rw_b0 = F(7);
  p.c = F(8); p.c_ctx = F(9); p.ada_w = F(10); p.ada_b = F(11); p.norm1_w = F(12); p.norm2_w = F(13);
  p.q_norm = F(16); p.k_norm = F(17); p.hgrn_lb = F(18); p.g_norm = F(19); p.mix = F(20);
  p.w0 = F(25); p.a0 = F(28); p.k_k = F(33); p.k_a = F(34); p.r_k = F(35); p.ln_w = F(36); p.ln_b = F(37);
  float* out = (float*)d_out;
  p.X = out; p.out_k = out + 12582912; p.out_v = out + 13107200; p.out_hf = out + 13631488; p.out_hb = out + 14155776;
  p.out_rf = out + 14680064; p.out_rb = out + 15728640;
  char* ws = (char*)d_ws; size_t off = 16384;
  p.bar = (unsigned*)ws;
  auto alloc = [&](size_t bytes) { char* r = ws + off; off += (bytes + 255) & ~(size_t)255; return r; };
  const size_t M1 = (size_t)1024 * 1024;
  p.w_in_t = (bf16_t*)alloc((size_t)3328 * 1024 * 2); p.w_out_t = (bf16_t*)alloc(M1 * 2);
  p.wr_t = (bf16_t*)alloc(M1 * 2); p.wk_t = (bf16_t*)alloc(M1 * 2); p.wv_t = (bf16_t*)alloc(M1 * 2); p.wo_t = (bf16_t*)alloc(M1 * 2);
  p.w1cat_t = (bf16_t*)alloc(128 * 1024 * 2); p.a1cat_t = (bf16_t*)alloc(128 * 1024 * 2); p.g1_t = (bf16_t*)alloc(128 * 1024 * 2);
  p.w2_t = (bf16_t*)alloc(2 * 1024 * 64 * 2); p.a2_t = (bf16_t*)alloc(2 * 1024 * 64 * 2); p.g2_t = (bf16_t*)alloc(1024 * 128 * 2);
  p.mlp1_t = (bf16_t*)alloc(2 * 4 * M1 * 2); p.mlp2_t = (bf16_t*)alloc(2 * 4 * M1 * 2);
  p.MOD = (float*)alloc((size_t)2 * 9 * 6144 * 4);
  const size_t TOKD = (size_t)NTOK * 1024;
  p.H = (bf16_t*)alloc(TOKD * 2);
  const size_t regL = off;
  p.Qbuf = (bf16_t*)alloc((size_t)NTOK * 512 * 2);
  p.Kp = (bf16_t*)alloc((size_t)32 * 256 * 64 * 2); p.Ks = (bf16_t*)alloc((size_t)16 * 1280 * 64 * 2);
  p.Vtp = (bf16_t*)alloc((size_t)32 * 64 * 256 * 2); p.Vts = (bf16_t*)alloc((size_t)16 * 64 * 1280 * 2);
  p.HG = (bf16_t*)alloc((size_t)NTOK * 2560 * 2);
  p.OF = (float*)alloc((size_t)NTOK * 512 * 4); p.OB = (float*)alloc((size_t)NTOK * 512 * 4);
  p.AO = (bf16_t*)alloc(TOKD * 2);
  size_t end0 = off;
  off = regL; p.U = (bf16_t*)alloc((size_t)NTOK * 4096 * 2);
  size_t endU = off;
  off = regL;
  p.R = (bf16_t*)alloc(TOKD * 2); p.Kx = (bf16_t*)alloc(TOKD * 2); p.Vx = (bf16_t*)alloc(TOKD * 2);
  p.LW = (bf16_t*)alloc((size_t)NTOK * 128 * 2); p.LA = (bf16_t*)alloc((size_t)NTOK * 128 * 2); p.LG = (bf16_t*)alloc((size_t)NTOK * 128 * 2);
  p.E0 = (bf16_t*)alloc(TOKD * 2); p.E1 = (bf16_t*)alloc(TOKD * 2); p.A1 = (bf16_t*)alloc(TOKD * 2);
  p.BS = (float*)alloc((size_t)2 * NTOK * 16 * 4);
  p.A0 = p.H; p.ZO = p.R;
  size_t end1 = off;
  size_t need = end0 > end1 ? end0 : end1; if (endU > need) need = endU;
  if (need > ws_size) fprintf(stderr, "workspace too small: need %zu have %zu\n", need, ws_size);
  int nj = 0, tiles = 0;
  auto job = [&](const float* src, bf16_t* dst, int K, int N) { p.jobs[nj].src = src; p.jobs[nj].dst = dst; p.jobs[nj].K = K; p.jobs[nj].N = N; p.jobs[nj].tile0 = tiles; p.jobs[nj].pad = 0; tiles += (K / 64) * (N / 64); ++nj; };
  job(F(38), p.mlp1_t, 1024, 4096); job(F(38) + 4 * M1, p.mlp1_t + 4 * M1, 1024, 4096);
  job(F(39), p.mlp2_t, 4096, 1024); job(F(39) + 4 * M1, p.mlp2_t + 4 * M1, 4096, 1024);
  job(F(14), p.w_in_t, 1024, 3328); job(F(15), p.w_out_t, 1024, 1024);
  job(F(21), p.wr_t, 1024, 1024); job(F(22), p.wk_t, 1024, 1024); job(F(23), p.wv_t, 1024, 1024); job(F(24), p.wo_t, 1024, 1024);
  job(F(26), p.w1cat_t, 1024, 64); job(F(26) + 65536, p.w1cat_t + 65536, 1024, 64);
  job(F(29), p.a1cat_t, 1024, 64); job(F(29) + 65536, p.a1cat_t + 65536, 1024, 64);
  job(F(31), p.g1_t, 1024, 128);
  job(F(27), p.w2_t, 64, 1024); job(F(27) + 65536, p.w2_t + 65536, 64, 1024);
  job(F(30), p.a2_t, 64, 1024); job(F(30) + 65536, p.a2_t + 65536, 64, 1024);
  job(F(32), p.g2_t, 128, 1024);
  p.njobs = nj; p.ntiles = tiles;

  static int grid_blocks = 0;
  if (!grid_blocks) {
    int dev = 0, cus = 0, per_cu = 0;
    hipGetDevice(&dev);
    hipDeviceGetAttribute(&cus, hipDeviceAttributeMultiprocessorCount, dev);
    hipOccupancyMaxActiveBlocksPerMultiprocessor(&per_cu, fwd_kernel, NT, 0);
    if (per_cu > 2) per_cu = 2;
    if (per_cu < 1) per_cu = 1;
    grid_blocks = cus * per_cu;
  }
  hipMemsetAsync(d_ws, 0, 16384, stream);
#if ONE_LAUNCH
  int lo = 0, hi = NPHASES;
  void* args[] = {(void*)&p, (void*)&lo, (void*)&hi};
  hipError_t e = hipLaunchCooperativeKernel((void*)fwd_kernel, dim3(grid_blocks), dim3(NT), args, 0, stream);
  if (e != hipSuccess) fprintf(stderr, "cooperative launch failed: %s (grid %d)\n", hipGetErrorString(e), grid_blocks);
#else
  for (int ph = 0; ph < NPHASES; ++ph) hipLaunchKernelGGL(fwd_kernel, dim3(grid_blocks), dim3(NT), 0, stream, p, ph, ph + 1);
#endif
}
```

Baseline: 2.077 ms.

## Pipeline GEMM LDS reads, software-pipeline HGRN/RWKV scans, add blend phase and work queue

The LDS-to-GLDS GEMM now issues all fragment reads up front through inline ds_read_b128 and splits the waitcnt, so the first half of the MFMAs can start while the second half's reads are still in flight. The HGRN and RWKV scans prefetch the next timestep's operands from LDS, and the HGRN global loads go two chunks ahead. RWKV staging is vectorised to uint2 loads with DPP reductions. A new blend phase writes the token-shifted RWKV inputs once, so the R/K/V projections can use the async global-to-LDS GEMM path; this adds one extra grid barrier and extra memory traffic. The attention/HGRN phase now hands out items through an atomic counter on the barrier word, which assumes that counter starts at zero on every launch.

```diff
diff --git a/kernel.hip b/kernel.hip
--- a/kernel.hip
+++ b/kernel.hip
@@ -63,6 +63,11 @@
   v += __int_as_float(__builtin_amdgcn_update_dpp(0, __float_as_int(v), 0xB1, 0xF, 0xF, true));
   v += __int_as_float(__builtin_amdgcn_update_dpp(0, __float_as_int(v), 0x4E, 0xF, 0xF, true));
   v += __int_as_float(__builtin_amdgcn_update_dpp(0, __float_as_int(v), 0x141, 0xF, 0xF, true));
+  return v;
+}
+__device__ __forceinline__ float hex_sum(float v) {
+  v = oct_sum(v);
+  v += __int_as_float(__builtin_amdgcn_update_dpp(0, __float_as_int(v), 0x140, 0xF, 0xF, true));
   return v;
 }
 __device__ __forceinline__ int mod_index(int row) { return row < NP ? 0 : 1 + ((row - NP) >> 10); }
@@ -244,6 +249,8 @@
 }
 
 #define LAS3 __attribute__((address_space(3)))
+template <int OFF>
+__device__ __forceinline__ bf16x8 lds_rd128(unsigned addr) { bf16x8 v; asm volatile("ds_read_b128 %0, %1 offset:%2" : "=v"(v) : "v"(addr), "n"(OFF) : "memory"); return v; }
 template <class EP>
 __device__ __forceinline__ void gemm_tile_glds(const bf16_t* __restrict__ A, int lda, const bf16_t* __restrict__ Bt, int K, int tm, int tn, const EP& ep, char* smem) {
   const int tid = threadIdx.x, lane = tid & 63, wid = __builtin_amdgcn_readfirstlane(tid >> 6), wm = wid >> 1, wn = wid & 1;
@@ -257,32 +264,41 @@
   const int lr = lane >> 3, c0 = (lane & 7) ^ (lr >> 1);
   const bf16_t* pa = A + (size_t)(tm * 128 + wid * 32 + lr) * lda;
   const bf16_t* pb = Bt + (size_t)(tn * 128 + wid * 32 + lr) * K;
+  const unsigned lbase = (unsigned)(uintptr_t)(LAS3 char*)smem;
+  const unsigned fsw = (unsigned)((fq ^ ((fr >> 1) & 7)) << 4);
+  const unsigned aA0 = lbase + (unsigned)((wm * 64 + fr) * 128) + fsw, aA1 = lbase + (unsigned)((wm * 64 + fr) * 128) + (fsw ^ 64u);
+  const unsigned aB0 = lbase + 32768u + (unsigned)((wn * 64 + fr) * 128) + fsw, aB1 = lbase + 32768u + (unsigned)((wn * 64 + fr) * 128) + (fsw ^ 64u);
 #define GLDS(kt, buf) do { _Pragma("unroll") for (int i = 0; i < 4; ++i) { const int cc_ = (c0 ^ ((i & 1) << 2)) * 8 + (kt) * 64; \
     __builtin_amdgcn_global_load_lds((const unsigned*)(pa + (size_t)(i * 8) * lda + cc_), (LAS3 unsigned*)(smem + (buf) * 16384 + (wid * 4 + i) * 1024), 16, 0, 0); \
     __builtin_amdgcn_global_load_lds((const unsigned*)(pb + (size_t)(i * 8) * K + cc_), (LAS3 unsigned*)(smem + 32768 + (buf) * 16384 + (wid * 4 + i) * 1024), 16, 0, 0); } } while (0)
   GLDS(0, 0);
   asm volatile("s_waitcnt vmcnt(0)" ::: "memory");
-  __syncthreads();
+  __builtin_amdgcn_s_barrier();
   for (int kt = 0; kt < nk; ++kt) {
     const int buf = kt & 1;
-    bf16x8 af[2][4], bfr[2][4];
-#pragma unroll
-    for (int kk = 0; kk < 2; ++kk) {
-#pragma unroll
-      for (int mi = 0; mi < 4; ++mi) { const int r = wm * 64 + mi * 16 + fr, c = kk * 4 + fq; af[kk][mi] = *(const bf16x8*)(smem + buf * 16384 + r * 128 + ((c ^ ((r >> 1) & 7)) << 4)); }
-#pragma unroll
-      for (int ni = 0; ni < 4; ++ni) { const int r = wn * 64 + ni * 16 + fr, c = kk * 4 + fq; bfr[kk][ni] = *(const bf16x8*)(smem + 32768 + buf * 16384 + r * 128 + ((c ^ ((r >> 1) & 7)) << 4)); }
-    }
-    asm volatile("s_waitcnt lgkmcnt(0)" ::: "memory");
     if (kt + 1 < nk) GLDS(kt + 1, buf ^ 1);
-#pragma unroll
-    for (int kk = 0; kk < 2; ++kk)
-#pragma unroll
-      for (int mi = 0; mi < 4; ++mi)
-#pragma unroll
-        for (int ni = 0; ni < 4; ++ni) acc[mi][ni] = __builtin_amdgcn_mfma_f32_16x16x32_bf16(bfr[kk][ni], af[kk][mi], acc[mi][ni], 0, 0, 0);
+    const unsigned bo = (unsigned)buf * 16384u;
+    bf16x8 a0[4], b0[4], a1[4], b1[4];
+    a0[0] = lds_rd128<0>(aA0 + bo); a0[1] = lds_rd128<2048>(aA0 + bo); a0[2] = lds_rd128<4096>(aA0 + bo); a0[3] = lds_rd128<6144>(aA0 + bo);
+    b0[0] = lds_rd128<0>(aB0 + bo); b0[1] = lds_rd128<2048>(aB0 + bo); b0[2] = lds_rd128<4096>(aB0 + bo); b0[3] = lds_rd128<6144>(aB0 + bo);
+    a1[0] = lds_rd128<0>(aA1 + bo); a1[1] = lds_rd128<2048>(aA1 + bo); a1[2] = lds_rd128<4096>(aA1 + bo); a1[3] = lds_rd128<6144>(aA1 + bo);
+    b1[0] = lds_rd128<0>(aB1 + bo); b1[1] = lds_rd128<2048>(aB1 + bo); b1[2] = lds_rd128<4096>(aB1 + bo); b1[3] = lds_rd128<6144>(aB1 + bo);
+    __builtin_amdgcn_sched_barrier(0);
+    asm volatile("s_waitcnt lgkmcnt(8)" : "+v"(a0[0]), "+v"(a0[1]), "+v"(a0[2]), "+v"(a0[3]), "+v"(b0[0]), "+v"(b0[1]), "+v"(b0[2]), "+v"(b0[3]) :: "memory");
+#pragma unroll
+    for (int mi = 0; mi < 4; ++mi)
+#pragma unroll
+      for (int ni = 0; ni < 4; ++ni) acc[mi][ni] = __builtin_amdgcn_mfma_f32_16x16x32_bf16(b0[ni], a0[mi], acc[mi][ni], 0, 0, 0);
+    __builtin_amdgcn_sched_barrier(0);
+    asm volatile("s_waitcnt lgkmcnt(0)" : "+v"(a1[0]), "+v"(a1[1]), "+v"(a1[2]), "+v"(a1[3]), "+v"(b1[0]), "+v"(b1[1]), "+v"(b1[2]), "+v"(b1[3]) :: "memory");
+#pragma unroll
+    for (int mi = 0; mi < 4; ++mi)
+#pragma unroll
+      for (int ni = 0; ni < 4; ++ni) acc[mi][ni] = __builtin_amdgcn_mfma_f32_16x16x32_bf16(b1[ni], a1[mi], acc[mi][ni], 0, 0, 0);
+    __builtin_amdgcn_sched_barrier(0);
     asm volatile("s_waitcnt vmcnt(0)" ::: "memory");
-    __syncthreads();
+    __builtin_amdgcn_s_barrier();
+    __builtin_amdgcn_sched_barrier(0);
   }
 #undef GLDS
   ep(acc, tm * 128 + wm * 64, tn * 128 + wn * 64, lane);
@@ -601,39 +617,54 @@
   float* obuf = (float*)(smem + 32768);
   const int lt = tid >> 4, lc = (tid & 15) * 4;
   const int kfseg = dir ? 1024 : 512;
-  uint2 rq, rk, rv;
+  uint2 rq, rk, rv, rq2, rk2, rv2;
   const int nch = T >> 4;
-#define HLOAD(cix) do { const int ts = (cix) * 16 + lt; const int tok = dir ? T - 1 - ts : ts; const bf16_t* src = p.HG + (size_t)(rowbase + tok) * 2560 + h * 64 + lc; \
-    rq = *(const uint2*)(src); rk = *(const uint2*)(src + kfseg); rv = *(const uint2*)(src + 1536); } while (0)
+#define HLOADX(cix, q_, k_, v_) do { const int ts = (cix) * 16 + lt; const int tok = dir ? T - 1 - ts : ts; const bf16_t* src = p.HG + (size_t)(rowbase + tok) * 2560 + h * 64 + lc; \
+    q_ = *(const uint2*)(src); k_ = *(const uint2*)(src + kfseg); v_ = *(const uint2*)(src + 1536); } while (0)
 #define HSTORE(buf) do { float* B = (float*)(smem + (buf) * 16384) + lt * 64 + lc; \
     const float k0 = bflo(rk.x), k1 = bfhi(rk.x), k2 = bflo(rk.y), k3 = bfhi(rk.y); \
     *(float4*)(B) = make_float4(1.f - k0, 1.f - k1, 1.f - k2, 1.f - k3); *(float4*)(B + 1024) = make_float4(k0, k1, k2, k3); \
     *(float4*)(B + 2048) = make_float4(bflo(rq.x), bfhi(rq.x), bflo(rq.y), bfhi(rq.y)); *(float4*)(B + 3072) = make_float4(bflo(rv.x), bfhi(rv.x), bflo(rv.y), bfhi(rv.y)); } while (0)
-  HLOAD(0); HSTORE(0); __syncthreads();
+  HLOADX(0, rq, rk, rv); HSTORE(0);
+  HLOADX(1, rq, rk, rv);
+  __syncthreads();
   float* OD = dir ? p.OB : p.OF;
   for (int cix = 0; cix < nch; ++cix) {
     const int buf = cix & 1;
-    if (cix + 1 < nch) HLOAD(cix + 1);
+    if (cix + 2 < nch) HLOADX(cix + 2, rq2, rk2, rv2);
     const float* B = (const float*)(smem + buf * 16384);
     float* ob = obuf + buf * 512;
-#pragma unroll 4
-    for (int t = 0; t < 16; ++t) {
-      const float* Bt = B + t * 64 + ks * 8;
-      const float vv = B[3072 + t * 64 + v];
-      const f32x2 vvv = (f32x2){vv, vv};
-      f32x2 o0 = (f32x2){0.f, 0.f}, o1 = (f32x2){0.f, 0.f};
-#pragma unroll
-      for (int q = 0; q < 2; ++q) {
-        const float4 f4 = *(const float4*)(Bt + q * 4), k4 = *(const float4*)(Bt + 1024 + q * 4), q4 = *(const float4*)(Bt + 2048 + q * 4);
-        S2[2 * q] = S2[2 * q] * (f32x2){f4.x, f4.y} + vvv * (f32x2){k4.x, k4.y};
-        S2[2 * q + 1] = S2[2 * q + 1] * (f32x2){f4.z, f4.w} + vvv * (f32x2){k4.z, k4.w};
-        o0 = S2[2 * q] * (f32x2){q4.x, q4.y} + o0; o1 = S2[2 * q + 1] * (f32x2){q4.z, q4.w} + o1;
-      }
-      const f32x2 os = o0 + o1;
-      const float o = oct_sum(os.x + os.y);
-      if (ks == 0) ob[t * 32 + (tid >> 3)] = o;
-    }
+    float4 cf[2], ck[2], cq[2]; float cv;
+#define HSTEP_LOAD(t_, f_, k_, q_, v_) do { const float* Bt = B + (t_) * 64 + ks * 8; \
+      f_[0] = *(const float4*)(Bt); f_[1] = *(const float4*)(Bt + 4); k_[0] = *(const float4*)(Bt + 1024); k_[1] = *(const float4*)(Bt + 1028); \
+      q_[0] = *(const float4*)(Bt + 2048); q_[1] = *(const float4*)(Bt + 2052); v_ = B[3072 + (t_) * 64 + v]; } while (0)
+    HSTEP_LOAD(0, cf, ck, cq, cv);
+#pragma unroll 1
+    for (int g = 0; g < 4; ++g) {
+      float op[4];
+#pragma unroll
+      for (int tt = 0; tt < 4; ++tt) {
+        const int t = g * 4 + tt;
+        float4 nf[2], nk[2], nq[2]; float nv;
+        { const int tn_ = (t + 1) & 15; HSTEP_LOAD(tn_, nf, nk, nq, nv); }
+        const f32x2 vvv = (f32x2){cv, cv};
+        f32x2 o0, o1;
+        S2[0] = S2[0] * (f32x2){cf[0].x, cf[0].y} + vvv * (f32x2){ck[0].x, ck[0].y};
+        S2[1] = S2[1] * (f32x2){cf[0].z, cf[0].w} + vvv * (f32x2){ck[0].z, ck[0].w};
+        S2[2] = S2[2] * (f32x2){cf[1].x, cf[1].y} + vvv * (f32x2){ck[1].x, ck[1].y};
+        S2[3] = S2[3] * (f32x2){cf[1].z, cf[1].w} + vvv * (f32x2){ck[1].z, ck[1].w};
+        o0 = S2[0] * (f32x2){cq[0].x, cq[0].y}; o1 = S2[1] * (f32x2){cq[0].z, cq[0].w};
+        o0 = S2[2] * (f32x2){cq[1].x, cq[1].y} + o0; o1 = S2[3] * (f32x2){cq[1].z, cq[1].w} + o1;
+        const f32x2 os = o0 + o1;
+        op[tt] = os.x + os.y;
+        cf[0] = nf[0]; cf[1] = nf[1]; ck[0] = nk[0]; ck[1] = nk[1]; cq[0] = nq[0]; cq[1] = nq[1]; cv = nv;
+      }
+#pragma unroll
+      for (int tt = 0; tt < 4; ++tt) { const float o = oct_sum(op[tt]); if (ks == 0) ob[(g * 4 + tt) * 32 + (tid >> 3)] = o; }
+    }
+#undef HSTEP_LOAD
     if (cix + 1 < nch) HSTORE(buf ^ 1);
+    rq = rq2; rk = rk2; rv = rv2;
     __syncthreads();
     if (tid < 128) {
       const int ft = tid >> 3, fc = (tid & 7) * 4;
@@ -641,7 +672,7 @@
       *(float4*)(OD + (size_t)(rowbase + tok) * 512 + h * 64 + half * 32 + fc) = *(const float4*)(ob + ft * 32 + fc);
     }
   }
-#undef HLOAD
+#undef HLOADX
 #undef HSTORE
   if (!grp) {
     float* so = (dir ? p.out_hb : p.out_hf) + (size_t)(b * 8 + h) * 4096;
@@ -651,13 +682,18 @@
 }
 
 __device__ __forceinline__ void mix0_phase(const Params& p, char* smem) {
-  for (int it = blockIdx.x; it < 1536; it += gridDim.x) {
-    const bool is_h = it < 256 || (it >= 768 && it < 1280);
-    if (is_h) {
-      const int grp = it < 256 ? 1 : 0, a = grp ? it : it - 768;
+  __shared__ int q_item;
+  for (;;) {
+    if (threadIdx.x == 0) q_item = (int)atomicAdd(&p.bar[0], 1u);
+    __syncthreads();
+    const int it = q_item;
+    __syncthreads();
+    if (it >= 1536) break;
+    if (it < 768) {
+      const int grp = it < 256 ? 1 : 0, a = grp ? it : it - 256;
       hgrn_item(p, grp, a >> 5, (a >> 2) & 7, (a >> 1) & 1, a & 1, smem);
     } else {
-      const int grp = it < 768 ? 1 : 0, a = grp ? it - 256 : it - 1280;
+      const int grp = it < 1280 ? 1 : 0, a = grp ? it - 768 : it - 1280;
       const int b = grp ? a >> 6 : a >> 4, h = grp ? (a >> 3) & 7 : (a >> 1) & 7, qb = grp ? a & 7 : a & 1;
       attn_item(p, grp, b, h, qb, smem);
     }
@@ -701,49 +737,60 @@
     for (int i = 0; i < 4; ++i) { Sa[i] = (f32x2){0.f, 0.f}; Sb[i] = (f32x2){0.f, 0.f}; }
   }
   const bf16_t* E = dir ? p.E1 : p.E0; const bf16_t* A = dir ? p.A1 : p.A0; bf16_t* Y = dir ? p.E1 : p.E0;
-  const float kkc = p.k_k[h * 64 + lane], kac = p.k_a[h * 64 + lane], rkc = p.r_k[h * 64 + lane];
+  const int lt = tid >> 4, lc = (tid & 15) * 4;
+  const float4 kkc = *(const float4*)(p.k_k + h * 64 + lc), kac = *(const float4*)(p.k_a + h * 64 + lc), rkc = *(const float4*)(p.r_k + h * 64 + lc);
   float* BSd = p.BS + (size_t)dir * NTOK * 16;
   float* ybuf = (float*)(smem + 49152);
-  float rg[4][5];
+  uint2 gr, gk, gv, ge, ga;
   const int nch = T >> 4;
-  const int lt = tid >> 4, lc = (tid & 15) * 4;
-#define RLOAD(cix) do { _Pragma("unroll") for (int i = 0; i < 4; ++i) { const int ts = (cix) * 16 + wid * 4 + i; const int tok = dir ? T - 1 - ts : ts; \
-    const size_t idx = (size_t)(rowbase + tok) * 1024 + h * 64 + lane; \
-    rg[i][0] = bf2f(p.R[idx]); rg[i][1] = bf2f(p.Kx[idx]); rg[i][2] = bf2f(p.Vx[idx]); rg[i][3] = bf2f(E[idx]); rg[i][4] = bf2f(A[idx]); } } while (0)
-#define RSTORE(cix, buf) do { _Pragma("unroll") for (int i = 0; i < 4; ++i) { const int tl_ = wid * 4 + i; const int ts = (cix) * 16 + tl_; const int tok = dir ? T - 1 - ts : ts; \
-    const float r_ = rg[i][0], k_ = rg[i][1], v_ = rg[i][2], e_ = rg[i][3], a_ = rg[i][4]; \
-    const float kx = k_ * kkc; const float ssq = wave_sum(kx * kx); const float kk = kx * rsqrtf(fmaxf(ssq, 1e-24f)); \
-    const float kd = k_ * (1.f + (a_ - 1.f) * kac); const float bsum = wave_sum(r_ * kd * rkc); \
-    float* B = (float*)(smem + (buf) * 24576) + tl_ * 64 + lane; \
-    B[0] = __expf(-e_); B[1024] = kk; B[2048] = kk * a_; B[3072] = kd; B[4096] = r_; B[5120] = v_; \
-    if (lane == 0 && wr) BSd[(size_t)(rowbase + tok) * 16 + h] = bsum; } } while (0)
+#define RLOAD(cix) do { const int ts = (cix) * 16 + lt; const int tok = dir ? T - 1 - ts : ts; const size_t idx = (size_t)(rowbase + tok) * 1024 + h * 64 + lc; \
+    gr = *(const uint2*)(p.R + idx); gk = *(const uint2*)(p.Kx + idx); gv = *(const uint2*)(p.Vx + idx); ge = *(const uint2*)(E + idx); ga = *(const uint2*)(A + idx); } while (0)
+#define RSTORE(cix, buf) do { const int ts = (cix) * 16 + lt; const int tok = dir ? T - 1 - ts : ts; \
+    const float r_[4] = {bflo(gr.x), bfhi(gr.x), bflo(gr.y), bfhi(gr.y)}, k_[4] = {bflo(gk.x), bfhi(gk.x), bflo(gk.y), bfhi(gk.y)}; \
+    const float e_[4] = {bflo(ge.x), bfhi(ge.x), bflo(ge.y), bfhi(ge.y)}, a_[4] = {bflo(ga.x), bfhi(ga.x), bflo(ga.y), bfhi(ga.y)}; \
+    const float kc_[4] = {kkc.x, kkc.y, kkc.z, kkc.w}, ac_[4] = {kac.x, kac.y, kac.z, kac.w}, rc_[4] = {rkc.x, rkc.y, rkc.z, rkc.w}; \
+    float kx[4], kd[4], ssq = 0.f, bsum = 0.f; \
+    _Pragma("unroll") for (int j = 0; j < 4; ++j) { kx[j] = k_[j] * kc_[j]; ssq += kx[j] * kx[j]; kd[j] = k_[j] * (1.f + (a_[j] - 1.f) * ac_[j]); bsum += r_[j] * kd[j] * rc_[j]; } \
+    ssq = hex_sum(ssq); bsum = hex_sum(bsum); const float rn = rsqrtf(fmaxf(ssq, 1e-24f)); \
+    float* B = (float*)(smem + (buf) * 24576) + lt * 64 + lc; \
+    *(float4*)(B) = make_float4(__expf(-e_[0]), __expf(-e_[1]), __expf(-e_[2]), __expf(-e_[3])); \
+    *(float4*)(B + 1024) = make_float4(kx[0] * rn, kx[1] * rn, kx[2] * rn, kx[3] * rn); \
+    *(float4*)(B + 2048) = make_float4(kx[0] * rn * a_[0], kx[1] * rn * a_[1], kx[2] * rn * a_[2], kx[3] * rn * a_[3]); \
+    *(float4*)(B + 3072) = make_float4(kd[0], kd[1], kd[2], kd[3]); \
+    *(float4*)(B + 4096) = make_float4(r_[0], r_[1], r_[2], r_[3]); \
+    *(float4*)(B + 5120) = make_float4(bflo(gv.x), bfhi(gv.x), bflo(gv.y), bfhi(gv.y)); \
+    if ((tid & 15) == 0 && wr) BSd[(size_t)(rowbase + tok) * 16 + h] = bsum; } while (0)
   RLOAD(0); RSTORE(0, 0); __syncthreads();
   for (int cix = 0; cix < nch; ++cix) {
     const int buf = cix & 1;
     if (cix + 1 < nch) RLOAD(cix + 1);
     const float* B = (const float*)(smem + buf * 24576);
     float* yb = ybuf + buf * 1024;
-#pragma unroll 4
+    float4 cw[2], ck[2], ca[2], cd[2], cr[2]; float cva, cvb;
+#define RSTEP_LOAD(t_, w_, k_, a_, d_, r_, va_, vb_) do { const float* Bt = B + (t_) * 64 + k8 * 8; \
+      w_[0] = *(const float4*)(Bt); w_[1] = *(const float4*)(Bt + 4); k_[0] = *(const float4*)(Bt + 1024); k_[1] = *(const float4*)(Bt + 1028); \
+      a_[0] = *(const float4*)(Bt + 2048); a_[1] = *(const float4*)(Bt + 2052); d_[0] = *(const float4*)(Bt + 3072); d_[1] = *(const float4*)(Bt + 3076); \
+      r_[0] = *(const float4*)(Bt + 4096); r_[1] = *(const float4*)(Bt + 4100); va_ = B[5120 + (t_) * 64 + vp]; vb_ = B[5120 + (t_) * 64 + vp + 32]; } while (0)
+    RSTEP_LOAD(0, cw, ck, ca, cd, cr, cva, cvb);
+#pragma unroll
     for (int t = 0; t < 16; ++t) {
-      const float* Bt = B + t * 64 + k8 * 8;
-      const float va = B[5120 + t * 64 + vp], vb = B[5120 + t * 64 + vp + 32];
+      float4 nw[2], nk[2], na[2], nd[2], nr[2]; float nva = 0.f, nvb = 0.f;
+      if (t + 1 < 16) RSTEP_LOAD(t + 1, nw, nk, na, nd, nr, nva, nvb);
       f32x2 w2[4], kk2[4];
 #pragma unroll
       for (int q = 0; q < 2; ++q) {
-        const float4 w4 = *(const float4*)(Bt + q * 4), k4 = *(const float4*)(Bt + 1024 + q * 4);
-        w2[2 * q] = (f32x2){w4.x, w4.y}; w2[2 * q + 1] = (f32x2){w4.z, w4.w};
-        kk2[2 * q] = (f32x2){k4.x, k4.y}; kk2[2 * q + 1] = (f32x2){k4.z, k4.w};
+        w2[2 * q] = (f32x2){cw[q].x, cw[q].y}; w2[2 * q + 1] = (f32x2){cw[q].z, cw[q].w};
+        kk2[2 * q] = (f32x2){ck[q].x, ck[q].y}; kk2[2 * q + 1] = (f32x2){ck[q].z, ck[q].w};
       }
       const f32x2 sa_a = (Sa[0] * kk2[0] + Sa[1] * kk2[1]) + (Sa[2] * kk2[2] + Sa[3] * kk2[3]);
       const f32x2 sa_b = (Sb[0] * kk2[0] + Sb[1] * kk2[1]) + (Sb[2] * kk2[2] + Sb[3] * kk2[3]);
       const float saa = -oct_sum(sa_a.x + sa_a.y), sab = -oct_sum(sa_b.x + sa_b.y);
-      const f32x2 saav = (f32x2){saa, saa}, sabv = (f32x2){sab, sab}, vav = (f32x2){va, va}, vbv = (f32x2){vb, vb};
+      const f32x2 saav = (f32x2){saa, saa}, sabv = (f32x2){sab, sab}, vav = (f32x2){cva, cva}, vbv = (f32x2){cvb, cvb};
       f32x2 ya = (f32x2){0.f, 0.f}, yb2 = (f32x2){0.f, 0.f};
 #pragma unroll
       for (int q = 0; q < 2; ++q) {
-        const float4 ka = *(const float4*)(Bt + 2048 + q * 4), kd = *(const float4*)(Bt + 3072 + q * 4), r4 = *(const float4*)(Bt + 4096 + q * 4);
-        const f32x2 ka0 = (f32x2){ka.x, ka.y}, ka1 = (f32x2){ka.z, ka.w}, kd0 = (f32x2){kd.x, kd.y}, kd1 = (f32x2){kd.z, kd.w};
-        const f32x2 r0 = (f32x2){r4.x, r4.y}, r1 = (f32x2){r4.z, r4.w};
+        const f32x2 ka0 = (f32x2){ca[q].x, ca[q].y}, ka1 = (f32x2){ca[q].z, ca[q].w}, kd0 = (f32x2){cd[q].x, cd[q].y}, kd1 = (f32x2){cd[q].z, cd[q].w};
+        const f32x2 r0 = (f32x2){cr[q].x, cr[q].y}, r1 = (f32x2){cr[q].z, cr[q].w};
         Sa[2 * q] = Sa[2 * q] * w2[2 * q] + (vav * kd0 + saav * ka0); Sa[2 * q + 1] = Sa[2 * q + 1] * w2[2 * q + 1] + (vav * kd1 + saav * ka1);
         Sb[2 * q] = Sb[2 * q] * w2[2 * q] + (vbv * kd0 + sabv * ka0); Sb[2 * q + 1] = Sb[2 * q + 1] * w2[2 * q + 1] + (vbv * kd1 + sabv * ka1);
         ya = Sa[2 * q] * r0 + ya; ya = Sa[2 * q + 1] * r1 + ya;
@@ -751,7 +798,13 @@
       }
       const float y_a = oct_sum(ya.x + ya.y), y_b = oct_sum(yb2.x + yb2.y);
       if (k8 == 0) { yb[t * 64 + vp] = y_a; yb[t * 64 + vp + 32] = y_b; }
-    }
+      if (t + 1 < 16) {
+#pragma unroll
+        for (int q = 0; q < 2; ++q) { cw[q] = nw[q]; ck[q] = nk[q]; ca[q] = na[q]; cd[q] = nd[q]; cr[q] = nr[q]; }
+        cva = nva; cvb = nvb;
+      }
+    }
+#undef RSTEP_LOAD
     if (cix + 1 < nch) RSTORE(cix + 1, buf ^ 1);
     __syncthreads();
     {
@@ -786,13 +839,23 @@
   }
 }
 
+__device__ __forceinline__ void blend_phase(const Params& p) {
+  const int gid = blockIdx.x * NT + threadIdx.x, nth = gridDim.x * NT;
+  for (int i = gid; i < NTOK * 128; i += nth) {
+    const int row = i >> 7, k = (i & 127) * 8;
+    ALoadShift a0{p.H, p.mix + 0 * 1024}, a2{p.H, p.mix + 2 * 1024}, a3{p.H, p.mix + 3 * 1024};
+    const size_t o = (size_t)row * 1024 + k;
+    *(uint4*)(p.E0 + o) = a0(row, k); *(uint4*)(p.E1 + o) = a2(row, k); *(uint4*)(p.A1 + o) = a3(row, k);
+  }
+}
+
 __device__ __forceinline__ void rwkv_proj_phase(const Params& p, char* smem) {
   const int nunits = 96 * 27;
   for (int u = blockIdx.x; u < nunits; u += gridDim.x) {
-    const int tm = u / 27, s = u % 27;
-    if (s < 8) { ALoadShift al{p.H, p.mix + 0 * 1024}; EpiAct<0> ep{p.R, 1024, nullptr}; gemm_tile(al, p.wr_t, 1024, tm, s, ep, smem); }
-    else if (s < 16) { ALoadShift al{p.H, p.mix + 2 * 1024}; EpiAct<0> ep{p.Kx, 1024, nullptr}; gemm_tile(al, p.wk_t, 1024, tm, s - 8, ep, smem); }
-    else if (s < 24) { ALoadShift al{p.H, p.mix + 3 * 1024}; EpiAct<0> ep{p.Vx, 1024, nullptr}; gemm_tile(al, p.wv_t, 1024, tm, s - 16, ep, smem); }
+    const int tm = u < 288 ? u / 3 : (u - 288) / 24, s = u < 288 ? 24 + u % 3 : (u - 288) % 24;
+    if (s < 8) { EpiAct<0> ep{p.R, 1024, nullptr}; gemm_tile_glds(p.E0, 1024, p.wr_t, 1024, tm, s, ep, smem); }
+    else if (s < 16) { EpiAct<0> ep{p.Kx, 1024, nullptr}; gemm_tile_glds(p.E1, 1024, p.wk_t, 1024, tm, s - 8, ep, smem); }
+    else if (s < 24) { EpiAct<0> ep{p.Vx, 1024, nullptr}; gemm_tile_glds(p.A1, 1024, p.wv_t, 1024, tm, s - 16, ep, smem); }
     else if (s == 24) { ALoadShift al{p.H, p.mix + 1 * 1024}; EpiAct<2> ep{p.LW, 128, nullptr}; gemm_tile(al, p.w1cat_t, 1024, tm, 0, ep, smem); }
     else if (s == 25) { ALoadShift al{p.H, p.mix + 4 * 1024}; EpiAct<0> ep{p.LA, 128, nullptr}; gemm_tile(al, p.a1cat_t, 1024, tm, 0, ep, smem); }
     else { ALoadShift al{p.H, p.mix + 5 * 1024}; EpiAct<3> ep{p.LG, 128, nullptr}; gemm_tile(al, p.g1_t, 1024, tm, 0, ep, smem); }
@@ -891,6 +954,7 @@
     case 15: if (ONLY_PHASE < 0 || ONLY_PHASE == 15) prenorm_phase(p, 1, 1, false); break;
     case 16: if (ONLY_PHASE < 0 || ONLY_PHASE == 16) { ALoadPlain al{p.H, 1024}; EpiAct<1> ep{p.U, 4096, nullptr}; gemm_phase(al, p.mlp1_t + (size_t)4096 * 1024, 1024, 32, ep, smem); } break;
     case 17: if (ONLY_PHASE < 0 || ONLY_PHASE == 17) { ALoadPlain al{p.U, 4096}; EpiResid ep{&p, 1, 5, false, dry}; gemm_phase(al, p.mlp2_t + (size_t)4096 * 1024, 4096, 8, ep, smem); } break;
+    case 18: blend_phase(p); break;
     default: break;
   }
 }
@@ -909,9 +973,9 @@
 #ifndef PROBE_DRY
 #define PROBE_DRY 0
 #endif
-#define PHASE(n) if (ph_lo <= n && n < ph_hi) { if ((PROBE_MASK >> n) & 1) { run_phase(p, n, smem); xcd_barrier(xb); } if ((PROBE_DRY >> n) & 1) { run_phase(p, n, smem, true); xcd_barrier(xb); } run_phase(p, n, smem); if (n + 1 < ph_hi) xcd_barrier(xb); }
-  PHASE(0) PHASE(1) PHASE(2) PHASE(3) PHASE(4) PHASE(5) PHASE(6) PHASE(7) PHASE(8) PHASE(9)
-  PHASE(10) PHASE(11) PHASE(12) PHASE(13) PHASE(14) PHASE(15) PHASE(16) PHASE(17)
+#define PHASE(n, sync_) { if ((PROBE_MASK >> n) & 1) { run_phase(p, n, smem); xcd_barrier(xb); } if ((PROBE_DRY >> n) & 1) { run_phase(p, n, smem, true); xcd_barrier(xb); } run_phase(p, n, smem); if (sync_) xcd_barrier(xb); }
+  PHASE(0, 1) PHASE(1, 1) PHASE(2, 1) PHASE(3, 1) PHASE(4, 1) PHASE(5, 1) PHASE(6, 1) PHASE(7, 1) PHASE(8, 1) PHASE(9, 1) PHASE(18, 1)
+  PHASE(10, 1) PHASE(11, 1) PHASE(12, 1) PHASE(13, 1) PHASE(14, 1) PHASE(15, 1) PHASE(16, 1) PHASE(17, 0)
 #undef PHASE
 }
 
```

After: 1.766 ms. -15.0%, faster.
